# Performance work log

Hardware: AMD Instinct MI355X
Metric: run time of the kernel (lower is better)

Reference implementation:

```python
"""One inference step (DEPTH layers) of a hybrid causal decoder, for a prompt group and a sample group sharing weights.

Layer: h = RMSNorm(x); one combined input projection h @ w_in is partitioned into
  differential-attention q (4 heads x 2 maps x 64), k (4 x 2 x 64), v (4 x 128),
  multi-scale pooling input u (4 groups x 64, windows 2/4/8/16, trailing),
  memory cross-attention queries (4 heads x 64) and three per-channel gate logits (3 x D_MODEL).
Each branch is projected to D_MODEL, merged by sigmoid gates, then one output projection; residual add.
Then x += ConvFFN(RMSNorm(x)) with a causal depthwise conv (width 3) on the gate path.
After the trunk: final RMSNorm. T5 relative-position bias (32 buckets x 4 heads, shared by all layers)
is added to both softmax maps of differential attention.

Inputs: x_prompt (BATCH, SEQ, D), x_sample (DEC_BATCH, DEC_SEQ, D), mem_prompt (BATCH, 256, D),
  cache_k / cache_v (DEPTH, N_PHYS, PAGE_SIZE, 4, 128) paged, page_table (DEC_BATCH, N_PAGES) int32,
  state_pool (DEPTH, DEC_BATCH, 15, 256), state_ffn_conv (DEPTH, DEC_BATCH, 2, D_FF),
  cache_mem_k / cache_mem_v (DEPTH, DEC_BATCH, 256, 4, 64), then weights.
Returns the tuple
  (y_prompt (BATCH, SEQ, D), y_sample (DEC_BATCH, DEC_SEQ, D),
   new_k_prompt (DEPTH, BATCH, SEQ, 4, 128), new_v_prompt (DEPTH, BATCH, SEQ, 4, 128),
   new_k_sample (DEPTH, DEC_BATCH, DEC_SEQ, 4, 128), new_v_sample (DEPTH, DEC_BATCH, DEC_SEQ, 4, 128),
   new_pool_prompt (DEPTH, BATCH, 15, 256), new_pool_sample (DEPTH, DEC_BATCH, 15, 256),
   new_conv_prompt (DEPTH, BATCH, 2, D_FF), new_conv_sample (DEPTH, DEC_BATCH, 2, D_FF),
   new_mem_k_prompt (DEPTH, BATCH, 256, 4, 64), new_mem_v_prompt (DEPTH, BATCH, 256, 4, 64)).
K/V rows are returned in row layout (rows, heads, 128) matching the trailing dims of the paged cache.
"""
import math
import jax, jax.numpy as jnp
from jax import lax
import numpy as np

D_MODEL = 1024
BATCH = 8
SEQ = 2048
DEPTH = 1
DEC_BATCH = 128
DEC_SEQ = 8
PAST_LEN = 2048
PAGE_SIZE = 128

N_DIFF_HEADS = 4
DIFF_HEAD_DIM = 64
DIFF_V_DIM = 2 * DIFF_HEAD_DIM
ATTN_WIDTH = N_DIFF_HEADS * DIFF_V_DIM
POOL_WINDOWS = (2, 4, 8, 16)
N_POOL_GROUPS = len(POOL_WINDOWS)
POOL_GROUP_DIM = 64
POOL_WIDTH = N_POOL_GROUPS * POOL_GROUP_DIM
POOL_STATE = max(POOL_WINDOWS) - 1
N_MEM_HEADS = 4
MEM_HEAD_DIM = 64
MEM_WIDTH = N_MEM_HEADS * MEM_HEAD_DIM
N_MEM = 256
N_BRANCHES = 3
D_FF = 2816
CONV_WIDTH = 3
N_BUCKETS = 32
MAX_DISTANCE = 128
Q_BLOCK = 128
EPS = 1e-6
NEG_INF = -1e30
IN_SIZES = (N_DIFF_HEADS * 2 * DIFF_HEAD_DIM, N_DIFF_HEADS * 2 * DIFF_HEAD_DIM, ATTN_WIDTH,
            POOL_WIDTH, MEM_WIDTH, N_BRANCHES * D_MODEL)
D_IN = sum(IN_SIZES)
IN_SPLITS = tuple(int(s) for s in np.cumsum(IN_SIZES)[:-1])


def rmsnorm(x, g):
    xf = x.astype(jnp.float32)
    y = xf * lax.rsqrt(jnp.mean(xf * xf, axis=-1, keepdims=True) + EPS)
    return (y * g.astype(jnp.float32)).astype(x.dtype)


def lambda_init(layer_idx):
    return 0.8 - 0.6 * math.exp(-0.3 * layer_idx)


def rel_bucket(rel):
    n = jnp.maximum(rel, 0)
    max_exact = N_BUCKETS // 2
    nf = jnp.maximum(n, 1).astype(jnp.float32)
    large = max_exact + (jnp.log(nf / max_exact) / math.log(MAX_DISTANCE / max_exact)
                         * (N_BUCKETS - max_exact)).astype(jnp.int32)
    large = jnp.minimum(large, N_BUCKETS - 1)
    return jnp.where(n < max_exact, n, large)


def diff_attn_block(qb, qpos_b, k, v, k_pos, rel_bias, lam):
    s = jnp.einsum('bqhcd,bkhcd->bchqk', qb.astype(jnp.float32), k.astype(jnp.float32)) * (DIFF_HEAD_DIM ** -0.5)
    rel = qpos_b[:, None] - k_pos[None, :]
    bias = jnp.transpose(rel_bias.astype(jnp.float32)[rel_bucket(rel)], (2, 0, 1))
    s = jnp.where(rel[None, None, None] >= 0, s + bias[None, None], NEG_INF)
    p = jax.nn.softmax(s, axis=-1)
    a = p[:, 0] - lam * p[:, 1]
    return jnp.einsum('bhqk,bkhe->bqhe', a, v.astype(jnp.float32))


def diff_attention(q, k, v, q_pos, k_pos, rel_bias, lam):
    B, Q = q.shape[0], q.shape[1]
    blk = Q_BLOCK if Q % Q_BLOCK == 0 else Q
    nb = Q // blk
    qb = jnp.moveaxis(q.reshape(B, nb, blk, N_DIFF_HEADS, 2, DIFF_HEAD_DIM), 1, 0)
    pb = q_pos.reshape(nb, blk)
    out = lax.map(lambda a: diff_attn_block(a[0], a[1], k, v, k_pos, rel_bias, lam), (qb, pb))
    return jnp.moveaxis(out, 0, 1).reshape(B, Q, N_DIFF_HEADS, DIFF_V_DIM)


def pool_mixer(u, prefix, pos, w_grp, scale):
    B, L, _ = u.shape
    P = prefix.shape[1]
    ext = jnp.concatenate([prefix, u], axis=1)
    c = jnp.pad(jnp.cumsum(ext.astype(jnp.float32), axis=1), ((0, 0), (1, 0), (0, 0)))
    means = []
    for gi, w in enumerate(POOL_WINDOWS):
        sl = slice(gi * POOL_GROUP_DIM, (gi + 1) * POOL_GROUP_DIM)
        win_sum = c[:, P + 1:P + 1 + L, sl] - c[:, P + 1 - w:P + 1 - w + L, sl]
        cnt = jnp.minimum(pos + 1, w).astype(jnp.float32)[None, :, None]
        means.append(win_sum / cnt)
    d = (jnp.concatenate(means, axis=-1) - u.astype(jnp.float32)).reshape(B, L, N_POOL_GROUPS, POOL_GROUP_DIM)
    y = jnp.einsum('blgc,gcd->blgd', d, w_grp.astype(jnp.float32)).reshape(B, L, POOL_WIDTH)
    y = y * scale.astype(jnp.float32)
    return y.astype(u.dtype), ext[:, ext.shape[1] - P:]


def mem_kv(mem, g, w):
    Bm, M, _ = mem.shape
    k, v = jnp.split(rmsnorm(mem, g) @ w, 2, axis=-1)
    return (k.reshape(Bm, M, N_MEM_HEADS, MEM_HEAD_DIM), v.reshape(Bm, M, N_MEM_HEADS, MEM_HEAD_DIM))


def conv_ffn(h, prefix, w_gate, w_up, conv_w, conv_b, w_down):
    L = h.shape[1]
    g = h @ w_gate
    u = h @ w_up
    ext = jnp.concatenate([prefix, g], axis=1)
    gc = conv_b
    for j in range(CONV_WIDTH):
        gc = gc + conv_w[j] * ext[:, j:j + L]
    f = (jax.nn.gelu(gc) * u) @ w_down
    return f, ext[:, ext.shape[1] - (CONV_WIDTH - 1):]


def layer(x, pos, k_past, v_past, k_pos, pool_prefix, conv_prefix, mem_k, mem_v, prm, rel_bias, lam_init):
    (norm1_g, w_in, lam_q1, lam_k1, lam_q2, lam_k2, subln_g, w_pool_grp, pool_scale,
     w_br_attn, w_br_pool, w_br_mem, w_out, norm2_g, w_ffn_gate, w_ffn_up,
     ffn_conv_w, ffn_conv_b, w_ffn_down) = prm
    B, L, _ = x.shape
    h = rmsnorm(x, norm1_g)
    q, k, v, u, qm, gl = jnp.split(h @ w_in, IN_SPLITS, axis=-1)
    q = q.reshape(B, L, N_DIFF_HEADS, 2, DIFF_HEAD_DIM)
    k = k.reshape(B, L, N_DIFF_HEADS, 2 * DIFF_HEAD_DIM)
    v = v.reshape(B, L, N_DIFF_HEADS, DIFF_V_DIM)
    k_all = k if k_past is None else jnp.concatenate([k_past.astype(k.dtype), k], axis=1)
    v_all = v if v_past is None else jnp.concatenate([v_past.astype(v.dtype), v], axis=1)
    K = k_all.shape[1]
    f32 = jnp.float32
    lam = (jnp.exp(jnp.sum(lam_q1.astype(f32) * lam_k1.astype(f32)))
           - jnp.exp(jnp.sum(lam_q2.astype(f32) * lam_k2.astype(f32))) + lam_init)
    o = diff_attention(q, k_all.reshape(B, K, N_DIFF_HEADS, 2, DIFF_HEAD_DIM), v_all, pos, k_pos, rel_bias, lam)
    o = (rmsnorm(o, subln_g) * (1.0 - lam_init)).astype(x.dtype).reshape(B, L, ATTN_WIDTH)
    pool_out, pool_state = pool_mixer(u, pool_prefix.astype(u.dtype), pos, w_pool_grp, pool_scale)
    qm = qm.reshape(B, L, N_MEM_HEADS, MEM_HEAD_DIM)
    sm = jnp.einsum('bqhd,bmhd->bhqm', qm.astype(f32), mem_k.astype(f32)) * (MEM_HEAD_DIM ** -0.5)
    pm = jax.nn.softmax(sm, axis=-1)
    om = jnp.einsum('bhqm,bmhd->bqhd', pm, mem_v.astype(f32)).astype(x.dtype).reshape(B, L, MEM_WIDTH)
    ga, gb, gm = jnp.split(jax.nn.sigmoid(gl), N_BRANCHES, axis=-1)
    merged = ga * (o @ w_br_attn) + gb * (pool_out @ w_br_pool) + gm * (om @ w_br_mem)
    x = x + merged @ w_out
    f, conv_state = conv_ffn(rmsnorm(x, norm2_g), conv_prefix.astype(x.dtype), w_ffn_gate, w_ffn_up,
                             ffn_conv_w, ffn_conv_b, w_ffn_down)
    x = x + f
    return x, k, v, pool_state, conv_state


def setup_inputs(seed: int = 0) -> dict:
    key = jax.random.key(seed)
    ks = jax.random.split(key, 40)
    n_pages = PAST_LEN // PAGE_SIZE
    n_phys = (DEC_BATCH * n_pages * 5) // 4
    nrm = lambda i, shape, s=1.0: jax.random.normal(ks[i], shape, jnp.float32) * s
    gain = lambda i, shape: 1.0 + 0.02 * jax.random.normal(ks[i], shape, jnp.float32)
    kv_shape = (DEPTH, n_phys, PAGE_SIZE, N_DIFF_HEADS, 2 * DIFF_HEAD_DIM)
    page_table = jax.random.permutation(ks[5], n_phys)[:DEC_BATCH * n_pages].reshape(DEC_BATCH, n_pages).astype(jnp.int32)
    return {
        'x_prompt': nrm(0, (BATCH, SEQ, D_MODEL)),
        'x_sample': nrm(1, (DEC_BATCH, DEC_SEQ, D_MODEL)),
        'mem_prompt': nrm(2, (BATCH, N_MEM, D_MODEL)),
        'cache_k': nrm(3, kv_shape),
        'cache_v': nrm(4, kv_shape),
        'page_table': page_table,
        'state_pool': nrm(6, (DEPTH, DEC_BATCH, POOL_STATE, POOL_WIDTH)),
        'state_ffn_conv': nrm(7, (DEPTH, DEC_BATCH, CONV_WIDTH - 1, D_FF)),
        'cache_mem_k': nrm(8, (DEPTH, DEC_BATCH, N_MEM, N_MEM_HEADS, MEM_HEAD_DIM)),
        'cache_mem_v': nrm(9, (DEPTH, DEC_BATCH, N_MEM, N_MEM_HEADS, MEM_HEAD_DIM)),
        'norm1_g': gain(10, (DEPTH, D_MODEL)),
        'w_in': nrm(11, (DEPTH, D_MODEL, D_IN), D_MODEL ** -0.5),
        'lam_q1': nrm(12, (DEPTH, DIFF_HEAD_DIM), 0.1),
        'lam_k1': nrm(13, (DEPTH, DIFF_HEAD_DIM), 0.1),
        'lam_q2': nrm(14, (DEPTH, DIFF_HEAD_DIM), 0.1),
        'lam_k2': nrm(15, (DEPTH, DIFF_HEAD_DIM), 0.1),
        'subln_g': gain(16, (DEPTH, DIFF_V_DIM)),
        'w_pool_grp': nrm(17, (DEPTH, N_POOL_GROUPS, POOL_GROUP_DIM, POOL_GROUP_DIM), POOL_GROUP_DIM ** -0.5),
        'pool_scale': 1.0 + 0.1 * nrm(18, (DEPTH, POOL_WIDTH)),
        'w_br_attn': nrm(19, (DEPTH, ATTN_WIDTH, D_MODEL), ATTN_WIDTH ** -0.5),
        'w_br_pool': nrm(20, (DEPTH, POOL_WIDTH, D_MODEL), POOL_WIDTH ** -0.5),
        'w_br_mem': nrm(21, (DEPTH, MEM_WIDTH, D_MODEL), MEM_WIDTH ** -0.5),
        'mem_norm_g': gain(22, (DEPTH, D_MODEL)),
        'w_mem_kv': nrm(23, (DEPTH, D_MODEL, 2 * MEM_WIDTH), D_MODEL ** -0.5),
        'w_out': nrm(24, (DEPTH, D_MODEL, D_MODEL), D_MODEL ** -0.5),
        'norm2_g': gain(25, (DEPTH, D_MODEL)),
        'w_ffn_gate': nrm(26, (DEPTH, D_MODEL, D_FF), D_MODEL ** -0.5),
        'w_ffn_up': nrm(27, (DEPTH, D_MODEL, D_FF), D_MODEL ** -0.5),
        'ffn_conv_w': nrm(28, (DEPTH, CONV_WIDTH, D_FF), CONV_WIDTH ** -0.5),
        'ffn_conv_b': nrm(29, (DEPTH, D_FF), 0.01),
        'w_ffn_down': nrm(30, (DEPTH, D_FF, D_MODEL), D_FF ** -0.5),
        'rel_bias': nrm(31, (N_BUCKETS, N_DIFF_HEADS), 0.5),
        'final_norm_g': gain(32, (D_MODEL,)),
    }


def reference(x_prompt, x_sample, mem_prompt, cache_k, cache_v, page_table, state_pool, state_ffn_conv,
              cache_mem_k, cache_mem_v, norm1_g, w_in, lam_q1, lam_k1, lam_q2, lam_k2, subln_g,
              w_pool_grp, pool_scale, w_br_attn, w_br_pool, w_br_mem, mem_norm_g, w_mem_kv, w_out,
              norm2_g, w_ffn_gate, w_ffn_up, ffn_conv_w, ffn_conv_b, w_ffn_down, rel_bias, final_norm_g):
    B, S, _ = x_prompt.shape
    DB, DS, _ = x_sample.shape
    n_pages = page_table.shape[1]
    page = cache_k.shape[2]
    past = n_pages * page
    pos_p = jnp.arange(S, dtype=jnp.int32)
    pos_s = past + jnp.arange(DS, dtype=jnp.int32)
    kpos_s = jnp.arange(past + DS, dtype=jnp.int32)
    xp, xs = x_prompt, x_sample
    kp_l, vp_l, ks_l, vs_l, poolp_l, pools_l, convp_l, convs_l, mkp_l, mvp_l = ([] for _ in range(10))
    for l in range(DEPTH):
        lam_init = lambda_init(l)
        prm = (norm1_g[l], w_in[l], lam_q1[l], lam_k1[l], lam_q2[l], lam_k2[l], subln_g[l], w_pool_grp[l],
               pool_scale[l], w_br_attn[l], w_br_pool[l], w_br_mem[l], w_out[l], norm2_g[l], w_ffn_gate[l],
               w_ffn_up[l], ffn_conv_w[l], ffn_conv_b[l], w_ffn_down[l])
        mk_p, mv_p = mem_kv(mem_prompt, mem_norm_g[l], w_mem_kv[l])
        pool0 = jnp.zeros((B, POOL_STATE, POOL_WIDTH), xp.dtype)
        conv0 = jnp.zeros((B, CONV_WIDTH - 1, D_FF), xp.dtype)
        xp, kp, vp, poolp, convp = layer(xp, pos_p, None, None, pos_p, pool0, conv0, mk_p, mv_p,
                                         prm, rel_bias, lam_init)
        k_past = cache_k[l][page_table].reshape(DB, past, N_DIFF_HEADS, 2 * DIFF_HEAD_DIM)
        v_past = cache_v[l][page_table].reshape(DB, past, N_DIFF_HEADS, DIFF_V_DIM)
        xs, ks_, vs_, pools, convs = layer(xs, pos_s, k_past, v_past, kpos_s, state_pool[l], state_ffn_conv[l],
                                           cache_mem_k[l], cache_mem_v[l], prm, rel_bias, lam_init)
        kp_l.append(kp); vp_l.append(vp); ks_l.append(ks_); vs_l.append(vs_)
        poolp_l.append(poolp); pools_l.append(pools); convp_l.append(convp); convs_l.append(convs)
        mkp_l.append(mk_p); mvp_l.append(mv_p)
    y_prompt = rmsnorm(xp, final_norm_g)
    y_sample = rmsnorm(xs, final_norm_g)
    return (y_prompt, y_sample, jnp.stack(kp_l), jnp.stack(vp_l), jnp.stack(ks_l), jnp.stack(vs_l),
            jnp.stack(poolp_l), jnp.stack(pools_l), jnp.stack(convp_l), jnp.stack(convs_l),
            jnp.stack(mkp_l), jnp.stack(mvp_l))
```

## Files before the change

kernel.hip:

```cpp
#include <hip/hip_runtime.h>
#include <cstdio>
#include <cstdint>

#define LAS __attribute__((address_space(3)))
#define GAS __attribute__((address_space(1)))
typedef unsigned short bf16;
typedef short bf16x8 __attribute__((ext_vector_type(8)));
typedef short s16x4 __attribute__((ext_vector_type(4)));
typedef float f32x4 __attribute__((ext_vector_type(4)));
typedef float f32x2 __attribute__((ext_vector_type(2)));
typedef unsigned u32x4 __attribute__((ext_vector_type(4)));
typedef unsigned u32x2 __attribute__((ext_vector_type(2)));
typedef GAS unsigned gu32;

constexpr int D = 1024, MP = 16384, MS = 1024, MT = MP + MS, MM = 2048, MA = MT + MM;
constexpr int SEQ = 2048, NB = 8, DB = 128, DS = 8, NPAGES = 16;
constexpr int DFF = 2816, NW1 = 5632, NGU = 5632;
constexpr float EPS = 1e-6f, LOG2E = 1.4426950408889634f, QSCALE = 0.125f * 1.4426950408889634f, NEGB = -1e30f;
constexpr float LAM_INIT = 0.2f;
constexpr size_t O_YP = 0, O_YS = 16777216, O_KP = 17825792, O_VP = 26214400, O_KS = 34603008, O_VS = 35127296,
                 O_POOLP = 35651584, O_POOLS = 35682304, O_CONVP = 36173824, O_CONVS = 36218880, O_MK = 36939776, O_MV = 37464064, O_END = 37988352;
constexpr size_t MiB = 1u << 20;
constexpr size_t WS_CTL = 0, CTL_ZERO_BYTES = 1 * MiB;
constexpr size_t WS_W1T = 2 * MiB, WS_WBR = 13 * MiB, WS_WOUT = 15 * MiB, WS_WGU = 17 * MiB, WS_WD = 28 * MiB;
constexpr size_t WS_XN = 34 * MiB, WS_QB = 72 * MiB, WS_KB = 89 * MiB, WS_VB = 106 * MiB, WS_QMB = 123 * MiB, WS_U = 132 * MiB, WS_G = 149 * MiB;
constexpr size_t WS_MKB = 251 * MiB, WS_MVB = 252 * MiB, WS_BR = 253 * MiB, WS_TMP = 287 * MiB, WS_MG = 355 * MiB, WS_X1 = 389 * MiB, WS_A2 = 457 * MiB;
constexpr size_t WS_SS = 491 * MiB, WS_GG = 493 * MiB, WS_UU = 587 * MiB, WS_ACT = 681 * MiB, WS_X2 = 775 * MiB, WS_END = 843 * MiB;
constexpr int CW_BAR = 4096;

__device__ __forceinline__ unsigned pk2(float lo, float hi) { unsigned r; asm("v_cvt_pk_bf16_f32 %0, %1, %2" : "=v"(r) : "v"(lo), "v"(hi)); return r; }
__device__ __forceinline__ float bflo(unsigned w) { return __builtin_bit_cast(float, w << 16); }
__device__ __forceinline__ float bfhi(unsigned w) { return __builtin_bit_cast(float, w & 0xffff0000u); }
template <int CTRL> __device__ __forceinline__ float dppx(float v) { return __builtin_bit_cast(float, __builtin_amdgcn_update_dpp(0, __builtin_bit_cast(int, v), CTRL, 0xf, 0xf, true)); }
#define SWAP16(v, a, b) unsigned a = __builtin_bit_cast(unsigned, v), b = a; asm("" : "+v"(b)); { auto r_ = __builtin_amdgcn_permlane16_swap(a, b, false, false); a = r_[0]; b = r_[1]; }
#define SWAP32(v, a, b) unsigned a = __builtin_bit_cast(unsigned, v), b = a; asm("" : "+v"(b)); { auto r_ = __builtin_amdgcn_permlane32_swap(a, b, false, false); a = r_[0]; b = r_[1]; }
__device__ __forceinline__ float sum16(float v) { SWAP16(v, a, b); return __builtin_bit_cast(float, a) + __builtin_bit_cast(float, b); }
__device__ __forceinline__ float sum32(float v) { SWAP32(v, a, b); return __builtin_bit_cast(float, a) + __builtin_bit_cast(float, b); }
__device__ __forceinline__ float max16(float v) { SWAP16(v, a, b); return fmaxf(__builtin_bit_cast(float, a), __builtin_bit_cast(float, b)); }
__device__ __forceinline__ float max32(float v) { SWAP32(v, a, b); return fmaxf(__builtin_bit_cast(float, a), __builtin_bit_cast(float, b)); }
__device__ __forceinline__ float sum_g4(float v) { return sum32(sum16(v)); }
__device__ __forceinline__ float max_g4(float v) { return max32(max16(v)); }
__device__ __forceinline__ float wave_sum(float v) {
    v += dppx<0xB1>(v); v += dppx<0x4E>(v); v += dppx<0x141>(v); v += dppx<0x140>(v);
    return sum_g4(v);
}
__device__ __forceinline__ float fexp2(float x) { return __builtin_amdgcn_exp2f(x); }
__device__ __forceinline__ float frcp(float x) { return __builtin_amdgcn_rcpf(x); }
__device__ __forceinline__ float frsq(float x) { return __builtin_amdgcn_rsqf(x); }

namespace pg8 {
constexpr int BM = 256, BK = 64, HALF = 128, HTB = HALF * BK * 2, STAGE_BYTES = 8 * HTB, NXCD = 8, WGM = 8;
__host__ __device__ __forceinline__ int lds_byte(int r, int c) { const int st = (r >> 4) * 2 + (c >> 5), rr = r & 15, cc = c & 31, ob = rr * 64 + cc * 2; return st * 1024 + (ob ^ (((ob >> 9) & 1) << 5)); }
__host__ __device__ __forceinline__ void stage_rc(int b, int& R, int& C) { const int st = b / 1024, sb = b % 1024, swz = sb ^ (((sb >> 9) & 1) << 5); R = (st >> 1) * 16 + swz / 64; C = (st & 1) * 32 + (swz % 64) / 2; }
__host__ __device__ __forceinline__ int perm32(int rho) { const int n = rho >> 4, i = rho & 15; return 8 * (i >> 2) + 4 * n + (i & 3); }

struct Unit { int pm, pn; };
struct Gemm { const bf16* A; const bf16* Bt; int K, lda, ldb; };

struct StaticOrder {
    int nM, nN, nwg, G, c;
    __device__ void init(int M, int N, int G_, int c_) { nM = M / BM; nN = N / BM; nwg = nM * nN; G = G_; c = c_; }
    __device__ bool next(int i, Unit& u) const {
        const long L = (long)i * G + c; if (L >= nwg) return false;
        int wgid = (int)L; { const int q = nwg / NXCD, r = nwg % NXCD, xcd = wgid % NXCD, off = wgid / NXCD; wgid = (xcd < r ? xcd * (q + 1) : r * (q + 1) + (xcd - r) * q) + off; }
        const int nig = WGM * nN, gid = wgid / nig, fm = gid * WGM, gsz = (nM - fm) < WGM ? (nM - fm) : WGM;
        u.pm = fm + ((wgid % nig) % gsz); u.pn = (wgid % nig) / gsz; return true;
    }
    __device__ __forceinline__ void a_ready(const Unit&) const {}
    __device__ __forceinline__ void done(const Unit&) const {}
};
struct Order1 {
    StaticOrder so; int G, c;
    __device__ void init(int G_, int c_) { so.init(MT, 5120, G_, c_); G = G_; c = c_; }
    __device__ bool next(int i, Unit& u) const {
        const long L = (long)i * G + c;
        if (L < so.nwg) return so.next(i, u);
        const int e = (int)(L - so.nwg); if (e >= 16) return false;
        u.pm = 68 + (e >> 1); u.pn = 20 + (e & 1); return true;
    }
    __device__ __forceinline__ void a_ready(const Unit&) const {}
    __device__ __forceinline__ void done(const Unit&) const {}
};

template <class Epi, class Sched>
__device__ __forceinline__ void gemm_phase(LAS unsigned char* lds, const Gemm g, const Sched& S, const Epi& E, const int tid) {
    const int wid = __builtin_amdgcn_readfirstlane(tid >> 6), lane = tid & 63, wr = wid >> 2, wc = wid & 3, fr = lane & 15, fq = lane >> 4;
    const int K = g.K, nt = K / BK;
    unsigned voffA[2], voffB[2];
#pragma unroll
    for (int i = 0; i < 2; ++i) { int R, C; stage_rc(tid * 16 + i * 8192, R, C); const int Rb = Epi::PERM ? ((R & ~31) + perm32(R & 31)) : R;
        voffA[i] = (unsigned)(R * g.lda + C) * 2u; voffB[i] = (unsigned)(Rb * g.ldb + C) * 2u; }
    const size_t kstep = (size_t)(BK * 2);
    const size_t hstepA = (size_t)HALF * g.lda * 2, hstepB = (size_t)HALF * g.ldb * 2;
    const size_t tstepA = 2 * hstepA, tstepB = 2 * hstepB;
    const unsigned ldsw = (unsigned)wid * 1024u;
    const int aoff = lds_byte(wr * 64 + fr, fq * 8), boff = lds_byte(wc * 32 + fr, fq * 8);
#define PG8_SA(b, h) (((b) * 2 + (h)) * HTB)
#define PG8_SB(b, h) ((4 + (b) * 2 + (h)) * HTB)
#define PG8_STAGE(bufoff, gbase, voff) do { _Pragma("unroll") for (int _i = 0; _i < 2; ++_i) \
        __builtin_amdgcn_global_load_lds((const unsigned*)((const char*)(gbase) + (voff)[_i]), (LAS unsigned*)(lds + (bufoff) + ldsw + _i * 8192), 16, 0, 0); } while (0)
#define PG8_LDA(dst, b, h) do { _Pragma("unroll") for (int m = 0; m < 4; ++m) _Pragma("unroll") for (int k = 0; k < 2; ++k) dst[m][k] = *(const LAS bf16x8*)(lds + PG8_SA(b, h) + aoff + m * 2048 + k * 1024); } while (0)
#define PG8_LDB(dst, b, h) do { _Pragma("unroll") for (int n = 0; n < 2; ++n) _Pragma("unroll") for (int k = 0; k < 2; ++k) dst[n][k] = *(const LAS bf16x8*)(lds + PG8_SB(b, h) + boff + n * 2048 + k * 1024); } while (0)
#define PG8_MMA(ai, bj, At, Bt) do { __builtin_amdgcn_s_setprio(1); _Pragma("unroll") for (int m = 0; m < 4; ++m) _Pragma("unroll") for (int n = 0; n < 2; ++n) _Pragma("unroll") for (int k = 0; k < 2; ++k) \
        acc[ai][bj][m][n] = __builtin_amdgcn_mfma_f32_16x16x32_bf16(Bt[n][k], At[m][k], acc[ai][bj][m][n], 0, 0, 0); __builtin_amdgcn_s_setprio(0); } while (0)
#define PG8_WAIT_V(n) asm volatile("s_waitcnt vmcnt(" #n ")" ::: "memory")
#define PG8_WAIT_L(n) asm volatile("s_waitcnt lgkmcnt(" #n ")" ::: "memory")
#define PG8_BAR __builtin_amdgcn_s_barrier()
#define PG8_SCHED __builtin_amdgcn_sched_barrier(0)
    Unit cur, nxt; int ui = 0;
    if (!S.next(0, cur)) return;
    f32x4 acc[2][2][4][2];
#pragma unroll
    for (int a = 0; a < 2; ++a)
#pragma unroll
        for (int b = 0; b < 2; ++b)
#pragma unroll
            for (int m = 0; m < 4; ++m)
#pragma unroll
                for (int n = 0; n < 2; ++n) acc[a][b][m][n] = (f32x4){0.f, 0.f, 0.f, 0.f};
    bf16x8 At[4][2], B0[2][2], B1[2][2];
    const char* cA = (const char*)g.A + (size_t)cur.pm * tstepA; const char* cB = (const char*)g.Bt + (size_t)cur.pn * tstepB;
    S.a_ready(cur);
    PG8_STAGE(PG8_SB(0, 0), cB, voffB); PG8_STAGE(PG8_SB(0, 1), cB + hstepB, voffB); PG8_STAGE(PG8_SA(0, 0), cA, voffA); PG8_STAGE(PG8_SA(0, 1), cA + hstepA, voffA);
    if (wr == 1) PG8_BAR;
    PG8_WAIT_V(2); PG8_BAR;
    PG8_STAGE(PG8_SB(1, 0), cB + kstep, voffB); PG8_STAGE(PG8_SA(1, 0), cA + kstep, voffA); PG8_STAGE(PG8_SB(1, 1), cB + hstepB + kstep, voffB);
    PG8_WAIT_V(6); PG8_BAR;
    for (;;) {
        const bool has_next = S.next(ui + 1, nxt);
        const char* nA = has_next ? (const char*)g.A + (size_t)nxt.pm * tstepA : cA; const char* nB = has_next ? (const char*)g.Bt + (size_t)nxt.pn * tstepB : cB;
        for (int t = 0; t < nt; t += 2) {
            const bool last = (t == nt - 2);
            const char* a1 = cA + (size_t)(t + 1) * kstep;
            const char* a2 = last ? nA : cA + (size_t)(t + 2) * kstep; const char* b2 = last ? nB : cB + (size_t)(t + 2) * kstep;
            const char* a3 = a2 + kstep; const char* b3 = b2 + kstep;
            if (last && has_next) S.a_ready(nxt);
            PG8_LDB(B0, 0, 0); PG8_LDB(B1, 0, 1); PG8_SCHED; PG8_LDA(At, 0, 0); PG8_STAGE(PG8_SA(1, 1), a1 + hstepA, voffA);
            PG8_WAIT_V(8); PG8_WAIT_L(0); PG8_BAR; PG8_MMA(0, 0, At, B0); PG8_MMA(0, 1, At, B1); PG8_BAR; PG8_SCHED;
            PG8_LDA(At, 0, 1); PG8_STAGE(PG8_SB(0, 0), b2, voffB); PG8_STAGE(PG8_SB(0, 1), b2 + hstepB, voffB); PG8_STAGE(PG8_SA(0, 0), a2, voffA);
            PG8_WAIT_V(8); PG8_WAIT_L(0); PG8_BAR; PG8_MMA(1, 0, At, B0); PG8_MMA(1, 1, At, B1); PG8_BAR; PG8_SCHED;
            PG8_LDB(B0, 1, 0); PG8_LDB(B1, 1, 1); PG8_SCHED; PG8_LDA(At, 1, 0); PG8_STAGE(PG8_SA(0, 1), a2 + hstepA, voffA);
            PG8_WAIT_V(8); PG8_WAIT_L(0); PG8_BAR; PG8_MMA(0, 0, At, B0); PG8_MMA(0, 1, At, B1); PG8_BAR; PG8_SCHED;
            PG8_LDA(At, 1, 1); PG8_STAGE(PG8_SB(1, 0), b3, voffB); PG8_STAGE(PG8_SB(1, 1), b3 + hstepB, voffB); PG8_STAGE(PG8_SA(1, 0), a3, voffA);
            PG8_WAIT_V(8); PG8_WAIT_L(0); PG8_BAR; PG8_MMA(1, 0, At, B0); PG8_MMA(1, 1, At, B1); PG8_BAR; PG8_SCHED;
        }
        if (wr == 0) PG8_BAR;
        E(acc, cur, wr, wc, fr, fq); S.done(cur);
        if (!has_next) break;
#pragma unroll
        for (int a = 0; a < 2; ++a)
#pragma unroll
            for (int b = 0; b < 2; ++b)
#pragma unroll
                for (int m = 0; m < 4; ++m)
#pragma unroll
                    for (int n = 0; n < 2; ++n) acc[a][b][m][n] = (f32x4){0.f, 0.f, 0.f, 0.f};
        cur = nxt; cA = nA; cB = nB; ++ui;
        if (wr == 1) PG8_BAR;
    }
    PG8_WAIT_V(0);
    PG8_BAR;
#undef PG8_SA
#undef PG8_SB
#undef PG8_STAGE
#undef PG8_LDA
#undef PG8_LDB
#undef PG8_MMA
#undef PG8_WAIT_V
#undef PG8_WAIT_L
#undef PG8_BAR
#undef PG8_SCHED
}

typedef f32x4 Acc[2][2][4][2];

struct Epi1 {
    static constexpr bool PERM = true;
    bf16 *Qb, *Kb, *Vb, *QMb, *G, *MKb, *MVb; float* U; float* out;
    __device__ __forceinline__ void operator()(const Acc& acc, const Unit& u, int wr, int wc, int fr, int fq) const {
        asm volatile("" : "+v"(fr), "+v"(fq));
        const int pn = u.pn, pm = u.pm;
        bf16* bd = nullptr; int bld = 0; float* fd = nullptr; int fld = 0; float sc = 1.f; bool sig = false;
        if (pm >= 68) { const size_t r0 = (size_t)(pm - 68) * 256; bld = 256; fld = 256;
            if (pn == 20) { bd = MKb + r0 * 256; fd = out + O_MK + r0 * 256; } else { bd = MVb + r0 * 256; fd = out + O_MV + r0 * 256; } }
        else {
            const bool smp = pm >= 64; const size_t r0 = (size_t)pm * 256, f0 = smp ? (size_t)(pm - 64) * 256 : r0;
            if (pn < 2) { bd = Qb + r0 * 512 + pn * 256; bld = 512; sc = QSCALE; }
            else if (pn < 4) { bd = Kb + r0 * 512 + (pn - 2) * 256; bld = 512; fd = out + (smp ? O_KS : O_KP) + f0 * 512 + (pn - 2) * 256; fld = 512; }
            else if (pn < 6) { bd = Vb + r0 * 512 + (pn - 4) * 256; bld = 512; fd = out + (smp ? O_VS : O_VP) + f0 * 512 + (pn - 4) * 256; fld = 512; }
            else if (pn == 6) { fd = U + r0 * 256; fld = 256; }
            else if (pn == 7) { bd = QMb + r0 * 256; bld = 256; sc = QSCALE; }
            else { bd = G + r0 * 3072 + (pn - 8) * 256; bld = 3072; sig = true; }
        }
        const int cl = wc * 32 + 8 * fq;
#pragma unroll
        for (int ai = 0; ai < 2; ++ai)
#pragma unroll
            for (int m = 0; m < 4; ++m) { const size_t rr = (size_t)(128 * ai + 64 * wr + 16 * m + fr);
#pragma unroll
                for (int bj = 0; bj < 2; ++bj) { f32x4 v0 = acc[ai][bj][m][0], v1 = acc[ai][bj][m][1];
                    if (fd) { float* p = fd + rr * fld + 128 * bj + cl; *(f32x4*)p = v0; *(f32x4*)(p + 4) = v1; }
                    if (bd) {
                        if (sig) {
#pragma unroll
                            for (int j = 0; j < 4; ++j) { v0[j] = frcp(1.f + fexp2(-LOG2E * v0[j])); v1[j] = frcp(1.f + fexp2(-LOG2E * v1[j])); } }
                        v0 = v0 * sc; v1 = v1 * sc;
                        u32x4 w; w.x = pk2(v0[0], v0[1]); w.y = pk2(v0[2], v0[3]); w.z = pk2(v1[0], v1[1]); w.w = pk2(v1[2], v1[3]);
                        *(u32x4*)(bd + rr * bld + 128 * bj + cl) = w; } } }
    }
};

template <int MODE> struct Epi3 {
    static constexpr bool PERM = true;
    const bf16* G; float* TMP; bf16* MG;
    __device__ __forceinline__ void operator()(const Acc& acc, const Unit& u, int wr, int wc, int fr, int fq) const {
        asm volatile("" : "+v"(fr), "+v"(fq));
        const size_t row0 = (size_t)u.pm * 256; const int col0 = u.pn * 256 + wc * 32 + 8 * fq;
#pragma unroll
        for (int ai = 0; ai < 2; ++ai)
#pragma unroll
            for (int m = 0; m < 4; ++m) { const size_t r = row0 + (size_t)(128 * ai + 64 * wr + 16 * m + fr);
#pragma unroll
                for (int bj = 0; bj < 2; ++bj) { const int c = col0 + 128 * bj;
                    const u32x4 gw = *(const u32x4*)(G + r * 3072 + c);
                    f32x4 a0 = acc[ai][bj][m][0], a1 = acc[ai][bj][m][1];
                    a0[0] *= bflo(gw.x); a0[1] *= bfhi(gw.x); a0[2] *= bflo(gw.y); a0[3] *= bfhi(gw.y);
                    a1[0] *= bflo(gw.z); a1[1] *= bfhi(gw.z); a1[2] *= bflo(gw.w); a1[3] *= bfhi(gw.w);
                    float* tp = TMP + r * 1024 + c;
                    if (MODE >= 1) { a0 = a0 + *(const f32x4*)tp; a1 = a1 + *(const f32x4*)(tp + 4); }
                    if (MODE <= 1) { *(f32x4*)tp = a0; *(f32x4*)(tp + 4) = a1; }
                    else { u32x4 w; w.x = pk2(a0[0], a0[1]); w.y = pk2(a0[2], a0[3]); w.z = pk2(a1[0], a1[1]); w.w = pk2(a1[2], a1[3]); *(u32x4*)(MG + r * 1024 + c) = w; } }
                asm volatile("" ::: "memory"); }
    }
};

struct Epi4 {
    static constexpr bool PERM = true;
    const float *xp, *xs, *g2; float* X1; bf16* A2; float* SS;
    __device__ __forceinline__ void operator()(const Acc& acc, const Unit& u, int wr, int wc, int fr, int fq) const {
        asm volatile("" : "+v"(fr), "+v"(fq));
        const int pm = u.pm, pn = u.pn; const size_t row0 = (size_t)pm * 256;
        const float* xsrc = pm >= 64 ? xs + (size_t)(pm - 64) * 256 * 1024 : xp + row0 * 1024;
        const int col0 = pn * 256 + wc * 32 + 8 * fq;
        f32x4 gg[2][2];
#pragma unroll
        for (int bj = 0; bj < 2; ++bj)
#pragma unroll
            for (int n = 0; n < 2; ++n) gg[bj][n] = *(const f32x4*)(g2 + col0 + 128 * bj + 4 * n);
#pragma unroll
        for (int ai = 0; ai < 2; ++ai)
#pragma unroll
            for (int m = 0; m < 4; ++m) { const size_t rr = (size_t)(128 * ai + 64 * wr + 16 * m + fr); float s = 0.f;
#pragma unroll
                for (int bj = 0; bj < 2; ++bj) { const int c = col0 + 128 * bj;
                    const float* xr = xsrc + rr * 1024 + c;
                    const f32x4 v0 = *(const f32x4*)xr + acc[ai][bj][m][0], v1 = *(const f32x4*)(xr + 4) + acc[ai][bj][m][1];
                    float* xo = X1 + (row0 + rr) * 1024 + c; *(f32x4*)xo = v0; *(f32x4*)(xo + 4) = v1;
                    s += (v0[0] * v0[0] + v0[1] * v0[1]) + (v0[2] * v0[2] + v0[3] * v0[3]) + (v1[0] * v1[0] + v1[1] * v1[1]) + (v1[2] * v1[2] + v1[3] * v1[3]);
                    const f32x4 h0 = v0 * gg[bj][0], h1 = v1 * gg[bj][1];
                    u32x4 w; w.x = pk2(h0[0], h0[1]); w.y = pk2(h0[2], h0[3]); w.z = pk2(h1[0], h1[1]); w.w = pk2(h1[2], h1[3]);
                    *(u32x4*)(A2 + (row0 + rr) * 1024 + c) = w; }
                s = sum_g4(s);
                if (fq == 0) SS[(row0 + rr) * 16 + pn * 4 + wc] = s;
                asm volatile("" ::: "memory"); }
    }
};

struct Epi5 {
    static constexpr bool PERM = true;
    const float* SS; bf16 *GG, *UU; float* out;
    __device__ __forceinline__ void operator()(const Acc& acc, const Unit& u, int wr, int wc, int fr, int fq) const {
        asm volatile("" : "+v"(fr), "+v"(fq));
        const size_t row0 = (size_t)u.pm * 256; const int ch0 = u.pn * 128 + wc * 32 + 8 * fq;
#pragma unroll
        for (int ai = 0; ai < 2; ++ai)
#pragma unroll
            for (int m = 0; m < 4; ++m) { const size_t r = row0 + (size_t)(128 * ai + 64 * wr + 16 * m + fr);
                const f32x4* sp = (const f32x4*)(SS + r * 16); const f32x4 s0 = sp[0], s1 = sp[1], s2 = sp[2], s3 = sp[3];
                const float ss = ((s0[0] + s0[1]) + (s0[2] + s0[3])) + ((s1[0] + s1[1]) + (s1[2] + s1[3])) + ((s2[0] + s2[1]) + (s2[2] + s2[3])) + ((s3[0] + s3[1]) + (s3[2] + s3[3]));
                const float rstd = frsq(ss * (1.f / 1024.f) + EPS);
                const f32x4 g0 = acc[ai][0][m][0] * rstd, g1 = acc[ai][0][m][1] * rstd, u0 = acc[ai][1][m][0] * rstd, u1 = acc[ai][1][m][1] * rstd;
                u32x4 w; w.x = pk2(g0[0], g0[1]); w.y = pk2(g0[2], g0[3]); w.z = pk2(g1[0], g1[1]); w.w = pk2(g1[2], g1[3]);
                *(u32x4*)(GG + r * DFF + ch0) = w;
                w.x = pk2(u0[0], u0[1]); w.y = pk2(u0[2], u0[3]); w.z = pk2(u1[0], u1[1]); w.w = pk2(u1[2], u1[3]);
                *(u32x4*)(UU + r * DFF + ch0) = w;
                const int ri = (int)r;
                if (ri < MP) { const int t = ri & (SEQ - 1); if (t >= SEQ - 2) { float* p = out + O_CONVP + ((size_t)(ri >> 11) * 2 + (t - (SEQ - 2))) * DFF + ch0; *(f32x4*)p = g0; *(f32x4*)(p + 4) = g1; } }
                else { const int rs = ri - MP, q = rs & 7; if (q >= 6) { float* p = out + O_CONVS + ((size_t)(rs >> 3) * 2 + (q - 6)) * DFF + ch0; *(f32x4*)p = g0; *(f32x4*)(p + 4) = g1; } }
                asm volatile("" ::: "memory"); }
    }
};

struct Epi6 {
    static constexpr bool PERM = true;
    const float* X1; float* X2;
    __device__ __forceinline__ void operator()(const Acc& acc, const Unit& u, int wr, int wc, int fr, int fq) const {
        asm volatile("" : "+v"(fr), "+v"(fq));
        const size_t row0 = (size_t)u.pm * 256; const int col0 = u.pn * 256 + wc * 32 + 8 * fq;
#pragma unroll
        for (int ai = 0; ai < 2; ++ai)
#pragma unroll
            for (int m = 0; m < 4; ++m) { const size_t r = row0 + (size_t)(128 * ai + 64 * wr + 16 * m + fr);
#pragma unroll
                for (int bj = 0; bj < 2; ++bj) { const size_t o = r * 1024 + col0 + 128 * bj;
                    const f32x4 v0 = *(const f32x4*)(X1 + o) + acc[ai][bj][m][0], v1 = *(const f32x4*)(X1 + o + 4) + acc[ai][bj][m][1];
                    *(f32x4*)(X2 + o) = v0; *(f32x4*)(X2 + o + 4) = v1; }
                asm volatile("" ::: "memory"); }
    }
};
}

#define XB_TMO      128
#define XB_XCNT(j)  (256  + 64 * (j))
#define XB_XSUB(j)  (1280 + 64 * (j))
#define XB_XGEN(j)  (2304 + 64 * (j))
#define XB_TOP      3328
#define XB_TOPGEN   3392
#define XCD_BAR_WORDS 3456
#define XB_SPIN_CAP (1u << 18)
__device__ __forceinline__ unsigned xb_ld(unsigned* p)              { return __hip_atomic_load(p, __ATOMIC_RELAXED, __HIP_MEMORY_SCOPE_AGENT); }
__device__ __forceinline__ unsigned xb_add(unsigned* p, unsigned v) { return __hip_atomic_fetch_add(p, v, __ATOMIC_RELAXED, __HIP_MEMORY_SCOPE_AGENT); }
__device__ __forceinline__ unsigned xb_xcc_id() { return (unsigned)__builtin_amdgcn_s_getreg((3 << 11) | 20) & 0xFu; }
#define XB_SPIN(cond, bar) do { unsigned _sp = 0; while (cond) { __builtin_amdgcn_s_sleep(1); \
    if ((++_sp & 255u) == 0u) { if (xb_ld(&(bar)[XB_TMO])) break; if (_sp > XB_SPIN_CAP) { atomicAdd(&(bar)[XB_TMO], 1u); break; } } } } while (0)
struct XcdBarrier { unsigned* bar; unsigned x; volatile LAS unsigned* st; };
__device__ __forceinline__ XcdBarrier xcd_barrier_post(unsigned* bar, volatile LAS unsigned* st) {
    XcdBarrier b; b.bar = bar; b.x = xb_xcc_id(); b.st = st;
    if (threadIdx.x == 0) (void)xb_add(&bar[XB_XCNT(b.x)], 1u);
    return b;
}
__device__ __forceinline__ void xcd_barrier_complete(unsigned* bar, unsigned x, unsigned& nloc, unsigned& nx) {
    const unsigned G = gridDim.x * gridDim.y * gridDim.z;
    unsigned sum, cnt, mine, sp = 0u;
    for (;;) {
        sum = 0u; cnt = 0u; mine = 0u;
#pragma unroll
        for (unsigned j = 0; j < 16; ++j) { const unsigned c = xb_ld(&bar[XB_XCNT(j)]); sum += c; cnt += (c > 0u) ? 1u : 0u; mine = (j == x) ? c : mine; }
        if (sum == G) break;
        __builtin_amdgcn_s_sleep(1);
        if ((++sp & 255u) == 0u) { if (xb_ld(&bar[XB_TMO])) break; if (sp > XB_SPIN_CAP) { atomicAdd(&bar[XB_TMO], 1u); break; } }
    }
    nloc = mine > 0u ? mine : 1u; nx = cnt > 0u ? cnt : 1u;
}
__device__ __forceinline__ void xcd_barrier(const XcdBarrier& b) {
    asm volatile("s_waitcnt vmcnt(0)" ::: "memory");
    __syncthreads();
    if (threadIdx.x == 0) {
        unsigned* bar = b.bar;
        __builtin_amdgcn_s_waitcnt(0);
        unsigned nloc = b.st[0], nx = b.st[1];
        if (nloc == 0u) { xcd_barrier_complete(bar, b.x, nloc, nx); b.st[0] = nloc; b.st[1] = nx; }
        const unsigned old = xb_add(&bar[XB_XSUB(b.x)], 1u);
        const unsigned gen = old / nloc;
        if (old + 1u == (gen + 1u) * nloc) {
            __builtin_amdgcn_fence(__ATOMIC_RELEASE, "agent");
            asm volatile("s_waitcnt vmcnt(0)" ::: "memory");
            const unsigned og = xb_add(&bar[XB_TOP], 1u);
            const unsigned tg = og / nx;
            if (og + 1u == (tg + 1u) * nx) xb_add(&bar[XB_TOPGEN], 1u);
            else XB_SPIN(xb_ld(&bar[XB_TOPGEN]) == tg, bar);
            __builtin_amdgcn_fence(__ATOMIC_ACQUIRE, "agent");
            xb_add(&bar[XB_XGEN(b.x)], 1u);
            asm volatile("s_waitcnt vmcnt(0)" ::: "memory");
        } else {
            XB_SPIN(xb_ld(&bar[XB_XGEN(b.x)]) == gen, bar);
            __builtin_amdgcn_fence(__ATOMIC_ACQUIRE, "agent");
            asm volatile("s_waitcnt vmcnt(0)" ::: "memory");
        }
    }
    __syncthreads();
}

constexpr int NWAVES = 8, NTHR = 512;
constexpr int RING_BYTES = 131072, LDSCTL_OFF = RING_BYTES, MISC_OFF = LDSCTL_OFF + 320, LDS_BYTES = 147456;
struct Args { const void* in[33]; float* out; unsigned char* ws; };

__device__ __forceinline__ void p0_transpose_item(const float* W, int N, bf16* WT, int ldt, int koff, int row_off, int mode, LAS float* scr, int item, int lane) {
    const int nblk = N / 32, kb = item / nblk, nb = item % nblk, k0 = 64 * kb, n0 = 32 * nb;
#pragma unroll 8
    for (int i = 0; i < 32; ++i) { const int kk = 2 * i + (lane >> 5); scr[kk * 33 + (lane & 31)] = W[(size_t)(k0 + kk) * N + n0 + (lane & 31)]; }
    asm volatile("s_waitcnt lgkmcnt(0)" ::: "memory");
    const int c = lane & 7;
    const int rbase = mode == 0 ? row_off + n0 : (256 * (n0 >> 7) + (n0 & 127) + (mode == 2 ? 128 : 0));
#pragma unroll
    for (int j = 0; j < 4; ++j) { const int n = (lane >> 3) + 8 * j; const LAS float* s = scr + (8 * c) * 33 + n;
        u32x4 o; o.x = pk2(s[0 * 33], s[1 * 33]); o.y = pk2(s[2 * 33], s[3 * 33]); o.z = pk2(s[4 * 33], s[5 * 33]); o.w = pk2(s[6 * 33], s[7 * 33]);
        *(u32x4*)(WT + (size_t)(rbase + n) * ldt + koff + k0 + 8 * c) = o; }
    asm volatile("s_waitcnt lgkmcnt(0)" ::: "memory");
}
__device__ __forceinline__ void rms_row_to_bf16(const float* xrow, const float* gain, bf16* orow, int lane) {
    const f32x4* xr = (const f32x4*)xrow + lane; const f32x4* gr = (const f32x4*)gain + lane;
    f32x4 v[4]; float s = 0.f;
#pragma unroll
    for (int j = 0; j < 4; ++j) { v[j] = xr[64 * j]; s += (v[j][0] * v[j][0] + v[j][1] * v[j][1]) + (v[j][2] * v[j][2] + v[j][3] * v[j][3]); }
    const float rstd = frsq(wave_sum(s) * (1.f / 1024.f) + EPS);
    u32x2* o8 = (u32x2*)orow + lane;
#pragma unroll
    for (int j = 0; j < 4; ++j) { const f32x4 gv = gr[64 * j]; u32x2 w; w.x = pk2(v[j][0] * rstd * gv[0], v[j][1] * rstd * gv[1]); w.y = pk2(v[j][2] * rstd * gv[2], v[j][3] * rstd * gv[3]); o8[64 * j] = w; }
}

template <int NMAP, int VD, bool CAUSAL>
__device__ __forceinline__ void flash_unit(LAS unsigned char* kv, const LAS float* T2h, const bf16* Qp, int qld, const bf16* Kp, int kld, const bf16* Vp, int vld,
                                           int NT, int qpos0, f32x4 (&O)[NMAP][VD / 16], float (&lsum)[NMAP], int tid, int wave, int lane) {
    constexpr int KROW = NMAP * 128, KPITCH = KROW + 32, VROW = VD * 2, VPITCH = VROW + 32, KBYTES = 64 * KPITCH, VBYTES = 64 * VPITCH, STG = KBYTES + VBYTES;
    constexpr int KCPR = KROW / 16, VCPR = VROW / 16, NKC = 64 * KCPR / NTHR, NVC = 64 * VCPR / NTHR, NDG = VD / 16;
    const int l16 = lane & 15, g = lane >> 4;
    bf16x8 qf[NMAP][2];
#pragma unroll
    for (int c = 0; c < NMAP; ++c)
#pragma unroll
        for (int ks = 0; ks < 2; ++ks) qf[c][ks] = *(const bf16x8*)(Qp + (size_t)(16 * wave + l16) * qld + c * 64 + ks * 32 + g * 8);
    float mrow[NMAP];
#pragma unroll
    for (int c = 0; c < NMAP; ++c) { mrow[c] = NEGB; lsum[c] = 0.f;
#pragma unroll
        for (int dg = 0; dg < NDG; ++dg) O[c][dg] = (f32x4){0.f, 0.f, 0.f, 0.f}; }
    u32x4 kr[NKC], vr[NVC];
    int krow[NKC], kch[NKC], vrow[NVC], vch[NVC];
#pragma unroll
    for (int i = 0; i < NKC; ++i) { const int idx = tid + i * NTHR; krow[i] = idx / KCPR; kch[i] = idx % KCPR; }
#pragma unroll
    for (int i = 0; i < NVC; ++i) { const int idx = tid + i * NTHR; vrow[i] = idx / VCPR; vch[i] = idx % VCPR; }
#define FL_GLOAD(t) do { _Pragma("unroll") for (int i = 0; i < NKC; ++i) kr[i] = *(const u32x4*)(Kp + (size_t)(64 * (t) + krow[i]) * kld + kch[i] * 8); \
                         _Pragma("unroll") for (int i = 0; i < NVC; ++i) vr[i] = *(const u32x4*)(Vp + (size_t)(64 * (t) + vrow[i]) * vld + vch[i] * 8); } while (0)
#define FL_LSTORE(buf) do { _Pragma("unroll") for (int i = 0; i < NKC; ++i) *(LAS u32x4*)(kv + (buf) * STG + krow[i] * KPITCH + kch[i] * 16) = kr[i]; \
                            _Pragma("unroll") for (int i = 0; i < NVC; ++i) *(LAS u32x4*)(kv + (buf) * STG + KBYTES + vrow[i] * VPITCH + vch[i] * 16) = vr[i]; } while (0)
    FL_GLOAD(0); FL_LSTORE(0);
    __syncthreads();
    const int qw0 = qpos0 + 16 * wave;
    for (int t = 0; t < NT; ++t) {
        const int buf = t & 1;
        if (t + 1 < NT) FL_GLOAD(t + 1);
        if (!CAUSAL || 64 * t <= qw0 + 15) {
            const LAS unsigned char* Kt = kv + buf * STG; const LAS unsigned char* Vt = Kt + KBYTES;
            f32x4 S[NMAP][4];
#pragma unroll
            for (int c = 0; c < NMAP; ++c)
#pragma unroll
                for (int kg = 0; kg < 4; ++kg) { f32x4 a = (f32x4){0.f, 0.f, 0.f, 0.f};
#pragma unroll
                    for (int ks = 0; ks < 2; ++ks) { const bf16x8 kf = *(const LAS bf16x8*)(Kt + (16 * kg + l16) * KPITCH + c * 128 + ks * 64 + g * 16);
                        a = __builtin_amdgcn_mfma_f32_16x16x32_bf16(kf, qf[c][ks], a, 0, 0, 0); }
                    S[c][kg] = a; }
            if (CAUSAL) {
                if (qw0 - (64 * t + 63) >= 128) { const float bfar = T2h[255];
#pragma unroll
                    for (int c = 0; c < NMAP; ++c)
#pragma unroll
                        for (int kg = 0; kg < 4; ++kg) S[c][kg] = S[c][kg] + bfar;
                } else {
#pragma unroll
                    for (int kg = 0; kg < 4; ++kg)
#pragma unroll
                        for (int i = 0; i < 4; ++i) { const int rel = (qw0 + l16) - (64 * t + 16 * kg + 4 * g + i); const float bb = T2h[rel < 0 ? 0 : (rel > 255 ? 255 : rel)];
#pragma unroll
                            for (int c = 0; c < NMAP; ++c) S[c][kg][i] = rel < 0 ? NEGB : S[c][kg][i] + bb; }
                }
            }
            bf16x8 pf[NMAP][2];
#pragma unroll
            for (int c = 0; c < NMAP; ++c) {
                float mx = S[c][0][0];
#pragma unroll
                for (int kg = 0; kg < 4; ++kg)
#pragma unroll
                    for (int i = 0; i < 4; ++i) mx = fmaxf(mx, S[c][kg][i]);
                mx = max_g4(mx);
                const float mn = fmaxf(mrow[c], mx), alpha = fexp2(mrow[c] - mn); mrow[c] = mn;
                float ps = 0.f;
#pragma unroll
                for (int kg = 0; kg < 4; ++kg)
#pragma unroll
                    for (int i = 0; i < 4; ++i) { const float p = fexp2(S[c][kg][i] - mn); S[c][kg][i] = p; ps += p; }
                lsum[c] = lsum[c] * alpha + ps;
#pragma unroll
                for (int dg = 0; dg < NDG; ++dg) O[c][dg] = O[c][dg] * alpha;
#pragma unroll
                for (int s = 0; s < 2; ++s) { u32x4 w; w.x = pk2(S[c][2 * s][0], S[c][2 * s][1]); w.y = pk2(S[c][2 * s][2], S[c][2 * s][3]);
                    w.z = pk2(S[c][2 * s + 1][0], S[c][2 * s + 1][1]); w.w = pk2(S[c][2 * s + 1][2], S[c][2 * s + 1][3]); pf[c][s] = __builtin_bit_cast(bf16x8, w); }
            }
#pragma unroll
            for (int dg = 0; dg < NDG; ++dg)
#pragma unroll
                for (int s = 0; s < 2; ++s) {
                    const LAS unsigned char* vp = Vt + (32 * s + 4 * g + (l16 >> 2)) * VPITCH + dg * 32 + (l16 & 3) * 8;
                    const s16x4 lo = __builtin_bit_cast(s16x4, __builtin_amdgcn_ds_read_tr16_b64_v4i16((LAS s16x4*)vp));
                    const s16x4 hi = __builtin_bit_cast(s16x4, __builtin_amdgcn_ds_read_tr16_b64_v4i16((LAS s16x4*)(vp + 16 * VPITCH)));
                    const bf16x8 vf = (bf16x8){lo[0], lo[1], lo[2], lo[3], hi[0], hi[1], hi[2], hi[3]};
#pragma unroll
                    for (int c = 0; c < NMAP; ++c) O[c][dg] = __builtin_amdgcn_mfma_f32_16x16x32_bf16(vf, pf[c][s], O[c][dg], 0, 0, 0);
                }
        }
        if (t + 1 < NT) FL_LSTORE(buf ^ 1);
        __syncthreads();
    }
#pragma unroll
    for (int c = 0; c < NMAP; ++c) { lsum[c] = sum_g4(lsum[c]); }
#undef FL_GLOAD
#undef FL_LSTORE
}

template <bool DIFF>
__device__ __forceinline__ void decode_item(LAS unsigned char* sm, const LAS float* T2h, int b, int h, const float* Kc, const float* Vc, const int* ptab,
                                            const bf16* Qrows  , int qld, const bf16* Knew, const bf16* Vnew  ,
                                            float lam, const float* subg, bf16* outp  , int tid, int wave, int lane) {
    constexpr int NG = DIFF ? 16 : 2, NKS = DIFF ? 4 : 2, NDG = DIFF ? 8 : 4, NS = NG / 2, VD = NDG * 16;
    asm volatile("" : "+v"(lane));
    const int l16 = lane & 15, g = lane >> 4, qn = l16 & 7, cn = l16 >> 3;
    bf16x8 qf[NKS];
#pragma unroll
    for (int ks = 0; ks < NKS; ++ks) {
        const bool on = DIFF ? (cn == (ks >> 1)) : (cn == 0);
        const bf16x8 z = (bf16x8){0, 0, 0, 0, 0, 0, 0, 0};
        const bf16x8 v = *(const bf16x8*)(Qrows + (size_t)qn * qld + 32 * ks + 8 * g);
        qf[ks] = on ? v : z;
    }
    int phys[2] = {0, 0};
    if (DIFF) { phys[0] = ptab[b * NPAGES + 2 * wave]; phys[1] = ptab[b * NPAGES + 2 * wave + 1]; }
    f32x4 S[NG + 1];
    f32x4 kb[2][2 * NKS];
#define DEC_KPTR(gi) (DIFF ? Kc + ((size_t)phys[(gi) >> 3] * 128 + 16 * ((gi) & 7) + l16) * 512 + h * 128 + 8 * g \
                           : Kc + ((size_t)(b * 256 + 32 * wave + 16 * (gi) + l16) * 4 + h) * 64 + 8 * g)
#define DEC_KLOAD(gi, dst) do { const float* kp_ = DEC_KPTR(gi); _Pragma("unroll") for (int ks = 0; ks < NKS; ++ks) { dst[2 * ks] = *(const f32x4*)(kp_ + 32 * ks); dst[2 * ks + 1] = *(const f32x4*)(kp_ + 32 * ks + 4); } } while (0)
    DEC_KLOAD(0, kb[0]);
#pragma unroll
    for (int gi = 0; gi < NG; ++gi) {
        if (gi + 1 < NG) DEC_KLOAD(gi + 1, kb[(gi + 1) & 1]);
        asm volatile("" ::: "memory");
        f32x4 a = (f32x4){0.f, 0.f, 0.f, 0.f};
#pragma unroll
        for (int ks = 0; ks < NKS; ++ks) { const f32x4 x0 = kb[gi & 1][2 * ks], x1 = kb[gi & 1][2 * ks + 1];
            u32x4 w; w.x = pk2(x0[0], x0[1]); w.y = pk2(x0[2], x0[3]); w.z = pk2(x1[0], x1[1]); w.w = pk2(x1[2], x1[3]);
            a = __builtin_amdgcn_mfma_f32_16x16x32_bf16(__builtin_bit_cast(bf16x8, w), qf[ks], a, 0, 0, 0); }
        S[gi] = a;
    }
#undef DEC_KLOAD
#undef DEC_KPTR
    S[NG] = (f32x4){NEGB, NEGB, NEGB, NEGB};
    if (DIFF) {
#pragma unroll
        for (int gi = 0; gi < NG; ++gi) {
            if (wave < 7 || gi < 8) { const float bfar = T2h[255]; S[gi] = S[gi] + bfar; }
            else {
#pragma unroll
                for (int i = 0; i < 4; ++i) { int rel = 2048 + qn - (256 * wave + 16 * gi + 4 * g + i); rel = rel > 255 ? 255 : rel; S[gi][i] += T2h[rel]; } }
        }
        if (wave == 0) {
            const int jr = l16 < 8 ? l16 : 7;
            f32x4 a = (f32x4){0.f, 0.f, 0.f, 0.f};
#pragma unroll
            for (int ks = 0; ks < NKS; ++ks) { const bf16x8 kf = *(const bf16x8*)(Knew + (size_t)jr * 512 + 32 * ks + 8 * g);
                a = __builtin_amdgcn_mfma_f32_16x16x32_bf16(kf, qf[ks], a, 0, 0, 0); }
#pragma unroll
            for (int i = 0; i < 4; ++i) { const int j = 4 * g + i; const int rel = qn - j; a[i] = (j < 8 && rel >= 0) ? a[i] + T2h[rel < 0 ? 0 : rel] : NEGB; }
            S[NG] = a;
        }
    }
    float mx = S[0][0];
#pragma unroll
    for (int gi = 0; gi < NG + 1; ++gi) { if (gi == NG && !DIFF) continue;
#pragma unroll
        for (int i = 0; i < 4; ++i) mx = fmaxf(mx, S[gi][i]); }
    mx = max_g4(mx);
    float ps = 0.f;
#pragma unroll
    for (int gi = 0; gi < NG + 1; ++gi) { if (gi == NG && !DIFF) continue;
#pragma unroll
        for (int i = 0; i < 4; ++i) { const float p = fexp2(S[gi][i] - mx); S[gi][i] = p; ps += p; } }
    ps = sum_g4(ps);
    f32x4 O[NDG];
#pragma unroll
    for (int dg = 0; dg < NDG; ++dg) O[dg] = (f32x4){0.f, 0.f, 0.f, 0.f};
    constexpr int VRS = DIFF ? 512 : 256;
    constexpr int NVB = NS * (NDG / 4);
    float vb[2][32];
#define DEC_VPTR(s) (DIFF ? Vc + ((size_t)phys[(s) >> 2] * 128 + 32 * ((s) & 3) + 4 * g) * 512 + h * 128 + l16 \
                          : Vc + ((size_t)(b * 256 + 32 * wave + 4 * g) * 4 + h) * 64 + l16)
#define DEC_VLOAD(bt, dst) do { const float* vp_ = DEC_VPTR((bt) / (NDG / 4)) + 64 * ((bt) % (NDG / 4)); _Pragma("unroll") for (int d4 = 0; d4 < 4; ++d4) _Pragma("unroll") for (int j = 0; j < 4; ++j) { \
        dst[8 * d4 + j] = vp_[(size_t)j * VRS + 16 * d4]; dst[8 * d4 + 4 + j] = vp_[(size_t)(16 + j) * VRS + 16 * d4]; } } while (0)
    DEC_VLOAD(0, vb[0]);
#pragma unroll
    for (int bt = 0; bt < NVB; ++bt) {
        if (bt + 1 < NVB) DEC_VLOAD(bt + 1, vb[(bt + 1) & 1]);
        asm volatile("" ::: "memory");
        const int s = bt / (NDG / 4), dgh = bt % (NDG / 4);
        u32x4 pw; pw.x = pk2(S[2 * s][0], S[2 * s][1]); pw.y = pk2(S[2 * s][2], S[2 * s][3]); pw.z = pk2(S[2 * s + 1][0], S[2 * s + 1][1]); pw.w = pk2(S[2 * s + 1][2], S[2 * s + 1][3]);
        const bf16x8 pf = __builtin_bit_cast(bf16x8, pw);
#pragma unroll
        for (int d4 = 0; d4 < 4; ++d4) { const float* x = &vb[bt & 1][8 * d4];
            u32x4 w; w.x = pk2(x[0], x[1]); w.y = pk2(x[2], x[3]); w.z = pk2(x[4], x[5]); w.w = pk2(x[6], x[7]);
            O[4 * dgh + d4] = __builtin_amdgcn_mfma_f32_16x16x32_bf16(__builtin_bit_cast(bf16x8, w), pf, O[4 * dgh + d4], 0, 0, 0); }
    }
#undef DEC_VLOAD
#undef DEC_VPTR
    if (DIFF && wave == 0) {
        u32x4 pw; pw.x = pk2(S[NG][0], S[NG][1]); pw.y = pk2(S[NG][2], S[NG][3]); pw.z = 0u; pw.w = 0u;
        const bf16x8 pf = __builtin_bit_cast(bf16x8, pw);
#pragma unroll
        for (int dg = 0; dg < NDG; ++dg) {
            unsigned short x[4];
#pragma unroll
            for (int j = 0; j < 4; ++j) { int kj = 4 * g + j; kj = kj < 8 ? kj : 7; x[j] = Vnew[(size_t)kj * 512 + 16 * dg + l16]; }
            u32x4 w; w.x = (unsigned)x[0] | ((unsigned)x[1] << 16); w.y = (unsigned)x[2] | ((unsigned)x[3] << 16); w.z = 0u; w.w = 0u;
            O[dg] = __builtin_amdgcn_mfma_f32_16x16x32_bf16(__builtin_bit_cast(bf16x8, w), pf, O[dg], 0, 0, 0);
        }
    }
    LAS float* OC = (LAS float*)sm; LAS float* ML = (LAS float*)(sm + 8 * 16 * VD * 4);
#pragma unroll
    for (int dg = 0; dg < NDG; ++dg) *(LAS f32x4*)(OC + (wave * 16 + l16) * VD + 16 * dg + 4 * g) = O[dg];
    if (g == 0) { ML[(wave * 16 + l16) * 2] = mx; ML[(wave * 16 + l16) * 2 + 1] = ps; }
    __syncthreads();
    {
        constexpr int DPL = VD / 64;
        const int q = wave;
        float o[DPL];
#pragma unroll
        for (int e = 0; e < DPL; ++e) o[e] = 0.f;
#pragma unroll
        for (int c = 0; c < (DIFF ? 2 : 1); ++c) { const int n = c * 8 + q;
            float M = NEGB;
#pragma unroll
            for (int w = 0; w < 8; ++w) M = fmaxf(M, ML[(w * 16 + n) * 2]);
            float L = 0.f, acc[DPL];
#pragma unroll
            for (int e = 0; e < DPL; ++e) acc[e] = 0.f;
#pragma unroll
            for (int w = 0; w < 8; ++w) { const float f = fexp2(ML[(w * 16 + n) * 2] - M); L += ML[(w * 16 + n) * 2 + 1] * f;
#pragma unroll
                for (int e = 0; e < DPL; ++e) acc[e] += OC[(w * 16 + n) * VD + DPL * lane + e] * f; }
            const float il = 1.f / L;
#pragma unroll
            for (int e = 0; e < DPL; ++e) o[e] += (c == 0 ? 1.f : -lam) * acc[e] * il;
        }
        if (DIFF) {
            const float ss = wave_sum(o[0] * o[0] + o[DPL - 1] * o[DPL - 1]);
            const float r = frsq(ss * (1.f / 128.f) + EPS) * (1.f - LAM_INIT);
            const unsigned w = pk2(o[0] * r * subg[DPL * lane], o[DPL - 1] * r * subg[DPL * lane + DPL - 1]);
            *(unsigned*)(outp + (size_t)q * 1024 + 2 * lane) = w;
        } else {
            const unsigned short v = (unsigned short)(pk2(o[0], 0.f) & 0xffffu);
            outp[(size_t)q * 1024 + lane] = v;
        }
    }
    __syncthreads();
}

#define x_prompt ((const float*)KA(0))
#define x_sample ((const float*)KA(1))
#define mem_prompt ((const float*)KA(2))
#define cache_k ((const float*)KA(3))
#define cache_v ((const float*)KA(4))
#define page_table ((const int*)KA(5))
#define state_pool ((const float*)KA(6))
#define state_conv ((const float*)KA(7))
#define cache_mem_k ((const float*)KA(8))
#define cache_mem_v ((const float*)KA(9))
#define norm1_g ((const float*)KA(10))
#define w_in ((const float*)KA(11))
#define lam_q1 ((const float*)KA(12))
#define lam_k1 ((const float*)KA(13))
#define lam_q2 ((const float*)KA(14))
#define lam_k2 ((const float*)KA(15))
#define subln_g ((const float*)KA(16))
#define w_pool_grp ((const float*)KA(17))
#define pool_scale ((const float*)KA(18))
#define w_br_attn ((const float*)KA(19))
#define w_br_pool ((const float*)KA(20))
#define w_br_mem ((const float*)KA(21))
#define mem_norm_g ((const float*)KA(22))
#define w_mem_kv ((const float*)KA(23))
#define w_out ((const float*)KA(24))
#define norm2_g ((const float*)KA(25))
#define w_ffn_gate ((const float*)KA(26))
#define w_ffn_up ((const float*)KA(27))
#define conv_w ((const float*)KA(28))
#define conv_b ((const float*)KA(29))
#define w_ffn_down ((const float*)KA(30))
#define rel_bias ((const float*)KA(31))
#define final_g ((const float*)KA(32))
#define W1t ((bf16*)(ws + WS_W1T))
#define Wbrt ((bf16*)(ws + WS_WBR))
#define Woutt ((bf16*)(ws + WS_WOUT))
#define Wgut ((bf16*)(ws + WS_WGU))
#define Wdt ((bf16*)(ws + WS_WD))
#define XN ((bf16*)(ws + WS_XN))
#define Qb ((bf16*)(ws + WS_QB))
#define Kb ((bf16*)(ws + WS_KB))
#define Vb ((bf16*)(ws + WS_VB))
#define QMb ((bf16*)(ws + WS_QMB))
#define U ((float*)(ws + WS_U))
#define Gt ((bf16*)(ws + WS_G))
#define MKb ((bf16*)(ws + WS_MKB))
#define MVb ((bf16*)(ws + WS_MVB))
#define BR ((bf16*)(ws + WS_BR))
#define TMP ((float*)(ws + WS_TMP))
#define MG ((bf16*)(ws + WS_MG))
#define X1 ((float*)(ws + WS_X1))
#define A2 ((bf16*)(ws + WS_A2))
#define SS ((float*)(ws + WS_SS))
#define GG ((bf16*)(ws + WS_GG))
#define UU ((bf16*)(ws + WS_UU))
#define ACT ((bf16*)(ws + WS_ACT))
#define X2 ((float*)(ws + WS_X2))
typedef const __attribute__((address_space(4))) unsigned long long* KAP;
#define KA(i) ((void*)ka_l[i])
#define ws ((unsigned char*)KA(34))
#define out ((float*)KA(33))
#define LANE_INIT() do { asm volatile("v_mbcnt_lo_u32_b32 %0, -1, 0\n\tv_mbcnt_hi_u32_b32 %0, -1, %0" : "=v"(lane)); wave = wave_s; tid = wave * 64 + lane; } while (0)
#define PHASE_ARGS() do { ka_l = ka; asm volatile("" : "+s"(ka_l)); LANE_INIT(); gw = vcu * NWAVES + wave; } while (0)
__global__ void __launch_bounds__(NTHR, 2) fwd_kernel(Args args) {
    extern __shared__ __attribute__((aligned(16))) unsigned char lds_raw[];
    LAS unsigned char* lds = (LAS unsigned char*)lds_raw;
    volatile LAS unsigned* MISC = (volatile LAS unsigned*)(lds + MISC_OFF);
    const int wave_s = __builtin_amdgcn_readfirstlane((int)threadIdx.x >> 6);
    int lane, tid, wave; LANE_INIT();
    const int G = gridDim.x; const int bx = blockIdx.x; const int vcu = (G % 8 == 0) ? (bx % 8) * (G / 8) + bx / 8 : bx;
    const KAP ka = (KAP)__builtin_amdgcn_kernarg_segment_ptr();
    KAP ka_l = ka; asm volatile("" : "+s"(ka_l));
    for (int u = tid; u < (LDS_BYTES - LDSCTL_OFF) / 4; u += NTHR) ((LAS unsigned*)(lds + LDSCTL_OFF))[u] = 0u;
    __syncthreads();
    XcdBarrier bar = xcd_barrier_post((unsigned*)(ws + WS_CTL) + CW_BAR, MISC + 8);
    int gw = vcu * NWAVES + wave; const int NGW = G * NWAVES;

    {
        LAS float* scr = (LAS float*)(lds + wave * 16384);
        constexpr int I1 = 16 * 160, I2 = 16 * 16, I3 = 8 * 32, I4 = 4 * 32, I5 = 4 * 32, I6 = 16 * 32, I7 = 16 * 88, I8 = 16 * 88, I9 = 44 * 32;
        constexpr int NITEMS = I1 + I2 + I3 + I4 + I5 + I6 + I7 + I8 + I9;
        for (int it = gw; it < NITEMS; it += NGW) {
            int r = it;
            if (r < I1) { p0_transpose_item(w_in, 5120, W1t, 1024, 0, 0, 0, scr, r, lane); continue; } r -= I1;
            if (r < I2) { p0_transpose_item(w_mem_kv, 512, W1t, 1024, 0, 5120, 0, scr, r, lane); continue; } r -= I2;
            if (r < I3) { p0_transpose_item(w_br_attn, 1024, Wbrt, 1024, 0, 0, 0, scr, r, lane); continue; } r -= I3;
            if (r < I4) { p0_transpose_item(w_br_pool, 1024, Wbrt, 1024, 512, 0, 0, scr, r, lane); continue; } r -= I4;
            if (r < I5) { p0_transpose_item(w_br_mem, 1024, Wbrt, 1024, 768, 0, 0, scr, r, lane); continue; } r -= I5;
            if (r < I6) { p0_transpose_item(w_out, 1024, Woutt, 1024, 0, 0, 0, scr, r, lane); continue; } r -= I6;
            if (r < I7) { p0_transpose_item(w_ffn_gate, DFF, Wgut, 1024, 0, 0, 1, scr, r, lane); continue; } r -= I7;
            if (r < I8) { p0_transpose_item(w_ffn_up, DFF, Wgut, 1024, 0, 0, 2, scr, r, lane); continue; } r -= I8;
            p0_transpose_item(w_ffn_down, 1024, Wdt, DFF, 0, 0, 0, scr, r, lane);
        }
        for (int m = gw; m < MA; m += NGW) {
            const float* src; const float* gain;
            if (m < MP) { src = x_prompt + (size_t)m * D; gain = norm1_g; }
            else if (m < MT) { src = x_sample + (size_t)(m - MP) * D; gain = norm1_g; }
            else { src = mem_prompt + (size_t)(m - MT) * D; gain = mem_norm_g; }
            rms_row_to_bf16(src, gain, XN + (size_t)m * D, lane);
        }
    }
    xcd_barrier(bar); PHASE_ARGS();

    {
        pg8::Gemm g{XN, W1t, 1024, 1024, 1024}; pg8::Order1 S; S.init(G, bx);
        pg8::Epi1 E{Qb, Kb, Vb, QMb, Gt, MKb, MVb, U, out};
        pg8::gemm_phase<pg8::Epi1, pg8::Order1>(lds, g, S, E, tid);
    }
    xcd_barrier(bar); PHASE_ARGS();

    {
        LAS float* T2 = (LAS float*)lds;
        LAS unsigned char* sm = lds + 4096;
        for (int idx = tid; idx < 1024; idx += NTHR) { const int hh = idx >> 8, n = idx & 255;
            int bk = n;
            if (n >= 16) { const float nf = (float)n; int lg = 16 + (int)(logf(nf / 16.f) / 2.0794415416798357f * 16.f); bk = lg < 31 ? lg : 31; }
            T2[idx] = rel_bias[bk * 4 + hh] * LOG2E; }
        const float e1 = wave_sum(lam_q1[lane] * lam_k1[lane]), e2 = wave_sum(lam_q2[lane] * lam_k2[lane]);
        const float lam = expf(e1) - expf(e2) + LAM_INIT;
        __syncthreads();
        const int l16 = lane & 15, g4 = lane >> 4;
        for (int p = vcu; p < 256; p += G) {
            const int bh = p >> 3, s = p & 7, b = bh >> 2, h = bh & 3;
            for (int half = 0; half < 2; ++half) {
                const int qb = half == 0 ? s : 15 - s; const int q0 = 128 * qb; const size_t rb = (size_t)b * SEQ;
                f32x4 O[2][8]; float ls[2];
                flash_unit<2, 128, true>(sm, T2 + h * 256, Qb + (rb + q0) * 512 + h * 128, 512, Kb + rb * 512 + h * 128, 512, Vb + rb * 512 + h * 128, 512,
                                         2 * qb + 2, q0, O, ls, tid, wave, lane);
                const float i0 = 1.f / ls[0], i1 = lam / ls[1];
                float ss = 0.f;
#pragma unroll
                for (int dg = 0; dg < 8; ++dg) { O[0][dg] = O[0][dg] * i0 - O[1][dg] * i1; ss += (O[0][dg][0] * O[0][dg][0] + O[0][dg][1] * O[0][dg][1]) + (O[0][dg][2] * O[0][dg][2] + O[0][dg][3] * O[0][dg][3]); }
                ss = sum_g4(ss);
                const float r = frsq(ss * (1.f / 128.f) + EPS) * (1.f - LAM_INIT);
                bf16* op = BR + (rb + q0 + 16 * wave + l16) * 1024 + h * 128 + 4 * g4;
#pragma unroll
                for (int dg = 0; dg < 8; ++dg) { const f32x4 sg = *(const f32x4*)(subln_g + 16 * dg + 4 * g4); const f32x4 o = O[0][dg] * r * sg;
                    u32x2 w; w.x = pk2(o[0], o[1]); w.y = pk2(o[2], o[3]); *(u32x2*)(op + 16 * dg) = w; }
            }
        }
        for (int it = vcu; it < DB * 4; it += G) {
            const int b = it >> 2, h = it & 3; const size_t r0 = (size_t)MP + (size_t)b * DS;
            decode_item<true>(sm, T2 + h * 256, b, h, cache_k, cache_v, page_table, Qb + r0 * 512 + h * 128, 512, Kb + r0 * 512 + h * 128, Vb + r0 * 512 + h * 128,
                              lam, subln_g, BR + r0 * 1024 + h * 128, tid, wave, lane);
        }
        for (int un = vcu; un < 512; un += G) {
            const int bh = un >> 4, qb = un & 15, b = bh >> 2, h = bh & 3; const size_t rb = (size_t)b * SEQ + 128 * qb;
            f32x4 O[1][4]; float ls[1];
            flash_unit<1, 64, false>(sm, T2, QMb + rb * 256 + h * 64, 256, MKb + (size_t)b * 256 * 256 + h * 64, 256, MVb + (size_t)b * 256 * 256 + h * 64, 256, 4, 0, O, ls, tid, wave, lane);
            const float i0 = 1.f / ls[0];
            bf16* op = BR + (rb + 16 * wave + l16) * 1024 + 768 + h * 64 + 4 * g4;
#pragma unroll
            for (int dg = 0; dg < 4; ++dg) { const f32x4 o = O[0][dg] * i0; u32x2 w; w.x = pk2(o[0], o[1]); w.y = pk2(o[2], o[3]); *(u32x2*)(op + 16 * dg) = w; }
        }
        for (int it = vcu; it < DB * 4; it += G) {
            const int b = it >> 2, h = it & 3; const size_t r0 = (size_t)MP + (size_t)b * DS;
            decode_item<false>(sm, T2, b, h, cache_mem_k, cache_mem_v, page_table, QMb + r0 * 256 + h * 64, 256, nullptr, nullptr, 0.f, subln_g, BR + r0 * 1024 + 768 + h * 64, tid, wave, lane);
        }
        {
            LAS float* E = (LAS float*)sm;
            LAS float* Dt = (LAS float*)(sm + 46 * 1024);
            for (int ti = vcu; ti < MT / 16; ti += G) {
                const bool smp = ti >= MP / 16;
                if (!smp) { const int r0 = 16 * ti, t0 = r0 & (SEQ - 1);
                    for (int idx = tid; idx < 31 * 64; idx += NTHR) { const int j = idx >> 6, c4 = idx & 63; const int t = t0 - 15 + j;
                        f32x4 v = (f32x4){0.f, 0.f, 0.f, 0.f}; if (t >= 0) v = *(const f32x4*)(U + (size_t)(r0 - 15 + j) * 256 + 4 * c4);
                        *(LAS f32x4*)(E + j * 256 + 4 * c4) = v; }
                } else { const int b0 = 2 * (ti - MP / 16);
                    for (int idx = tid; idx < 46 * 64; idx += NTHR) { const int jj = idx >> 6, c4 = idx & 63; const int sq = jj / 23, j = jj % 23; const int b = b0 + sq;
                        const f32x4 v = j < 15 ? *(const f32x4*)(state_pool + ((size_t)b * 15 + j) * 256 + 4 * c4) : *(const f32x4*)(U + ((size_t)MP + (size_t)b * 8 + (j - 15)) * 256 + 4 * c4);
                        *(LAS f32x4*)(E + jj * 256 + 4 * c4) = v; }
                }
                __syncthreads();
                {   const int ch = tid & 255, gi = ch >> 6, w = 2 << gi;
#pragma unroll
                    for (int k = 0; k < 8; ++k) { const int tk = (tid >> 8) + 2 * k;
                        int base, cnt;
                        if (!smp) { base = 15 + tk; const int pos = ((16 * ti) & (SEQ - 1)) + tk; cnt = pos + 1 < w ? pos + 1 : w; }
                        else { base = (tk >> 3) * 23 + 15 + (tk & 7); cnt = w; }
                        float sacc = 0.f;
                        for (int j = 0; j < w; ++j) sacc += E[(base - j) * 256 + ch];
                        Dt[tk * 256 + ch] = sacc / (float)cnt - E[base * 256 + ch]; }
                }
                __syncthreads();
                {   const int och = tid & 255, gi = och >> 6, o = och & 63, th = tid >> 8;
                    float acc[8];
#pragma unroll
                    for (int k = 0; k < 8; ++k) acc[k] = 0.f;
                    const float* wp = w_pool_grp + (size_t)gi * 4096 + o;
                    for (int c = 0; c < 64; c += 4) {
                        const float w0 = wp[(c + 0) * 64], w1 = wp[(c + 1) * 64], w2 = wp[(c + 2) * 64], w3 = wp[(c + 3) * 64];
#pragma unroll
                        for (int k = 0; k < 8; ++k) { const f32x4 dv = *(const LAS f32x4*)(Dt + (8 * th + k) * 256 + gi * 64 + c); acc[k] += dv[0] * w0 + dv[1] * w1 + dv[2] * w2 + dv[3] * w3; }
                    }
                    const float psc = pool_scale[och];
#pragma unroll
                    for (int k = 0; k < 8; ++k) BR[(size_t)(16 * ti + 8 * th + k) * 1024 + 512 + och] = (bf16)(pk2(acc[k] * psc, 0.f) & 0xffffu);
                }
                __syncthreads();
            }
            for (int idx = bx * NTHR + tid; idx < (NB + DB) * 15 * 64; idx += G * NTHR) {
                const int c4 = idx & 63, rj = idx >> 6;
                if (rj < NB * 15) { const int b = rj / 15, j = rj % 15; *(f32x4*)(out + O_POOLP + (size_t)rj * 256 + 4 * c4) = *(const f32x4*)(U + ((size_t)b * SEQ + SEQ - 15 + j) * 256 + 4 * c4); }
                else { const int r2 = rj - NB * 15, b = r2 / 15, j = r2 % 15;
                    const f32x4 v = j < 7 ? *(const f32x4*)(state_pool + ((size_t)b * 15 + 8 + j) * 256 + 4 * c4) : *(const f32x4*)(U + ((size_t)MP + (size_t)b * 8 + (j - 7)) * 256 + 4 * c4);
                    *(f32x4*)(out + O_POOLS + (size_t)r2 * 256 + 4 * c4) = v; }
            }
        }
    }
    xcd_barrier(bar); PHASE_ARGS();

    {
        pg8::StaticOrder S; S.init(MT, 1024, G, bx);
        { pg8::Gemm g{BR, Wbrt, 512, 1024, 1024}; pg8::Epi3<0> E{Gt, TMP, MG}; pg8::gemm_phase<pg8::Epi3<0>, pg8::StaticOrder>(lds, g, S, E, tid); }
        { pg8::Gemm g{BR + 512, Wbrt + 512, 256, 1024, 1024}; pg8::Epi3<1> E{Gt + 1024, TMP, MG}; pg8::gemm_phase<pg8::Epi3<1>, pg8::StaticOrder>(lds, g, S, E, tid); }
        { pg8::Gemm g{BR + 768, Wbrt + 768, 256, 1024, 1024}; pg8::Epi3<2> E{Gt + 2048, TMP, MG}; pg8::gemm_phase<pg8::Epi3<2>, pg8::StaticOrder>(lds, g, S, E, tid); }
    }
    xcd_barrier(bar); PHASE_ARGS();

    {
        pg8::Gemm g{MG, Woutt, 1024, 1024, 1024}; pg8::StaticOrder S; S.init(MT, 1024, G, bx);
        pg8::Epi4 E{x_prompt, x_sample, norm2_g, X1, A2, SS};
        pg8::gemm_phase<pg8::Epi4, pg8::StaticOrder>(lds, g, S, E, tid);
    }
    xcd_barrier(bar); PHASE_ARGS();

    {
        pg8::Gemm g{A2, Wgut, 1024, 1024, 1024}; pg8::StaticOrder S; S.init(MT, NGU, G, bx);
        pg8::Epi5 E{SS, GG, UU, out};
        pg8::gemm_phase<pg8::Epi5, pg8::StaticOrder>(lds, g, S, E, tid);
    }
    xcd_barrier(bar); PHASE_ARGS();

    {
        constexpr int CPR = DFF / 8;
        for (long idx = (long)bx * NTHR + tid; idx < (long)MT * CPR; idx += (long)G * NTHR) {
            const int row = (int)(idx / CPR), ch0 = (int)(idx % CPR) * 8;
            const u32x4 g0w = *(const u32x4*)(GG + (size_t)row * DFF + ch0), uw = *(const u32x4*)(UU + (size_t)row * DFF + ch0);
            float g0[8], g1[8], g2[8], uu[8];
            g0[0] = bflo(g0w.x); g0[1] = bfhi(g0w.x); g0[2] = bflo(g0w.y); g0[3] = bfhi(g0w.y); g0[4] = bflo(g0w.z); g0[5] = bfhi(g0w.z); g0[6] = bflo(g0w.w); g0[7] = bfhi(g0w.w);
            uu[0] = bflo(uw.x); uu[1] = bfhi(uw.x); uu[2] = bflo(uw.y); uu[3] = bfhi(uw.y); uu[4] = bflo(uw.z); uu[5] = bfhi(uw.z); uu[6] = bflo(uw.w); uu[7] = bfhi(uw.w);
            int tpos; bool smp = row >= MP; int sb = 0;
            if (!smp) tpos = row & (SEQ - 1); else { tpos = (row - MP) & 7; sb = (row - MP) >> 3; }
#pragma unroll
            for (int e = 0; e < 8; ++e) { g1[e] = 0.f; g2[e] = 0.f; }
            if (tpos >= 1) { const u32x4 w = *(const u32x4*)(GG + (size_t)(row - 1) * DFF + ch0);
                g1[0] = bflo(w.x); g1[1] = bfhi(w.x); g1[2] = bflo(w.y); g1[3] = bfhi(w.y); g1[4] = bflo(w.z); g1[5] = bfhi(w.z); g1[6] = bflo(w.w); g1[7] = bfhi(w.w); }
            else if (smp) { const float* sp = state_conv + ((size_t)sb * 2 + 1) * DFF + ch0;
#pragma unroll
                for (int e = 0; e < 8; ++e) g1[e] = sp[e]; }
            if (tpos >= 2) { const u32x4 w = *(const u32x4*)(GG + (size_t)(row - 2) * DFF + ch0);
                g2[0] = bflo(w.x); g2[1] = bfhi(w.x); g2[2] = bflo(w.y); g2[3] = bfhi(w.y); g2[4] = bflo(w.z); g2[5] = bfhi(w.z); g2[6] = bflo(w.w); g2[7] = bfhi(w.w); }
            else if (smp) { const float* sp = state_conv + ((size_t)sb * 2 + tpos) * DFF + ch0;
#pragma unroll
                for (int e = 0; e < 8; ++e) g2[e] = sp[e]; }
            float a[8];
#pragma unroll
            for (int e = 0; e < 8; ++e) { const int ch = ch0 + e;
                const float gc = conv_b[ch] + conv_w[ch] * g2[e] + conv_w[DFF + ch] * g1[e] + conv_w[2 * DFF + ch] * g0[e];
                const float z = 0.7978845608028654f * (gc + 0.044715f * gc * gc * gc);
                const float ge = gc * frcp(1.f + fexp2(-2.f * LOG2E * z));
                a[e] = ge * uu[e]; }
            u32x4 w; w.x = pk2(a[0], a[1]); w.y = pk2(a[2], a[3]); w.z = pk2(a[4], a[5]); w.w = pk2(a[6], a[7]);
            *(u32x4*)(ACT + (size_t)row * DFF + ch0) = w;
        }
    }
    xcd_barrier(bar); PHASE_ARGS();

    {
        pg8::Gemm g{ACT, Wdt, DFF, DFF, DFF}; pg8::StaticOrder S; S.init(MT, 1024, G, bx);
        pg8::Epi6 E{X1, X2};
        pg8::gemm_phase<pg8::Epi6, pg8::StaticOrder>(lds, g, S, E, tid);
    }
    xcd_barrier(bar); PHASE_ARGS();

    for (int m = gw; m < MT; m += NGW) {
        const f32x4* xr = (const f32x4*)(X2 + (size_t)m * D) + lane; const f32x4* gr = (const f32x4*)final_g + lane;
        f32x4 v[4]; float s = 0.f;
#pragma unroll
        for (int j = 0; j < 4; ++j) { v[j] = xr[64 * j]; s += (v[j][0] * v[j][0] + v[j][1] * v[j][1]) + (v[j][2] * v[j][2] + v[j][3] * v[j][3]); }
        const float rstd = frsq(wave_sum(s) * (1.f / 1024.f) + EPS);
        f32x4* o = (f32x4*)(out + (m < MP ? O_YP + (size_t)m * D : O_YS + (size_t)(m - MP) * D)) + lane;
#pragma unroll
        for (int j = 0; j < 4; ++j) o[64 * j] = v[j] * rstd * gr[64 * j];
    }
}

#undef ws
#undef out
extern "C" void kernel_launch(void* const* d_in, const int* in_sizes, int n_in, void* d_out, int out_size, void* d_ws, size_t ws_size, hipStream_t stream) {
    static int grid = 0;
    if (grid == 0) {
        if (n_in != 33 || (size_t)out_size != O_END || ws_size < WS_END) { fprintf(stderr, "kernel_launch: unexpected shapes (n_in %d, out %d, ws %zu)\n", n_in, out_size, ws_size); grid = -1; return; }
        int dev = 0, cus = 0;
        if (hipGetDevice(&dev) != hipSuccess || hipDeviceGetAttribute(&cus, hipDeviceAttributeMultiprocessorCount, dev) != hipSuccess) { grid = -1; return; }
        if (hipFuncSetAttribute((const void*)fwd_kernel, hipFuncAttributeMaxDynamicSharedMemorySize, LDS_BYTES) != hipSuccess) { fprintf(stderr, "kernel_launch: hipFuncSetAttribute failed\n"); grid = -1; return; }
        int per_cu = 0;
        if (hipOccupancyMaxActiveBlocksPerMultiprocessor(&per_cu, (const void*)fwd_kernel, NTHR, LDS_BYTES) != hipSuccess || per_cu < 1) fprintf(stderr, "kernel_launch: occupancy query reports %d\n", per_cu);
        (void)hipGetLastError();
        grid = cus;
    }
    if (grid < 0) return;
    if (hipMemsetAsync((char*)d_ws + WS_CTL, 0, CTL_ZERO_BYTES, stream) != hipSuccess) return;
    Args a{};
    for (int i = 0; i < 33; ++i) a.in[i] = d_in[i];
    a.out = (float*)d_out; a.ws = (unsigned char*)d_ws;
    hipLaunchKernelGGL(fwd_kernel, dim3(grid), dim3(NTHR), LDS_BYTES, stream, a);
}
```

Before: 1.383 ms.

## Fuse branch-merge GEMMs via K-hooks, split-K decoder down-proj, rework conv-GELU loop

The three branch-projection GEMMs (with the fp32 TMP round trip between them) become one K=1024 GEMM. Mid-K hooks rescale the accumulators by the ratio of successive gate values, so each branch still gets its own gate, and the last gate is applied in the epilogue. The down-projection for the 1024 sample rows is split along K into 11 chunks that write fp32 partials; the final RMSNorm sums these with X1, aimed at better load balance for the small M. The causal conv-GELU loop now handles 8 consecutive rows per thread, reusing prior-row values and loading weights once. The bf16 pack becomes a builtin conversion. The costs are extra partial-buffer traffic, added reciprocal precision error from the gate-ratio trick (clamped at 1e-20), and more code complexity.

```diff
diff --git a/kernel.hip b/kernel.hip
--- a/kernel.hip
+++ b/kernel.hip
@@ -28,7 +28,8 @@
 constexpr size_t WS_SS = 491 * MiB, WS_GG = 493 * MiB, WS_UU = 587 * MiB, WS_ACT = 681 * MiB, WS_X2 = 775 * MiB, WS_END = 843 * MiB;
 constexpr int CW_BAR = 4096;
 
-__device__ __forceinline__ unsigned pk2(float lo, float hi) { unsigned r; asm("v_cvt_pk_bf16_f32 %0, %1, %2" : "=v"(r) : "v"(lo), "v"(hi)); return r; }
+typedef __bf16 bf16x2_t __attribute__((ext_vector_type(2)));
+__device__ __forceinline__ unsigned pk2(float lo, float hi) { const f32x2 v = {lo, hi}; const bf16x2_t b = __builtin_convertvector(v, bf16x2_t); return __builtin_bit_cast(unsigned, b); }
 __device__ __forceinline__ float bflo(unsigned w) { return __builtin_bit_cast(float, w << 16); }
 __device__ __forceinline__ float bfhi(unsigned w) { return __builtin_bit_cast(float, w & 0xffff0000u); }
 template <int CTRL> __device__ __forceinline__ float dppx(float v) { return __builtin_bit_cast(float, __builtin_amdgcn_update_dpp(0, __builtin_bit_cast(int, v), CTRL, 0xf, 0xf, true)); }
@@ -54,7 +55,7 @@
 __host__ __device__ __forceinline__ void stage_rc(int b, int& R, int& C) { const int st = b / 1024, sb = b % 1024, swz = sb ^ (((sb >> 9) & 1) << 5); R = (st >> 1) * 16 + swz / 64; C = (st & 1) * 32 + (swz % 64) / 2; }
 __host__ __device__ __forceinline__ int perm32(int rho) { const int n = rho >> 4, i = rho & 15; return 8 * (i >> 2) + 4 * n + (i & 3); }
 
-struct Unit { int pm, pn; };
+struct Unit { int pm, pn, ko; };
 struct Gemm { const bf16* A; const bf16* Bt; int K, lda, ldb; };
 
 struct StaticOrder {
@@ -64,7 +65,7 @@
         const long L = (long)i * G + c; if (L >= nwg) return false;
         int wgid = (int)L; { const int q = nwg / NXCD, r = nwg % NXCD, xcd = wgid % NXCD, off = wgid / NXCD; wgid = (xcd < r ? xcd * (q + 1) : r * (q + 1) + (xcd - r) * q) + off; }
         const int nig = WGM * nN, gid = wgid / nig, fm = gid * WGM, gsz = (nM - fm) < WGM ? (nM - fm) : WGM;
-        u.pm = fm + ((wgid % nig) % gsz); u.pn = (wgid % nig) / gsz; return true;
+        u.pm = fm + ((wgid % nig) % gsz); u.pn = (wgid % nig) / gsz; u.ko = 0; return true;
     }
     __device__ __forceinline__ void a_ready(const Unit&) const {}
     __device__ __forceinline__ void done(const Unit&) const {}
@@ -76,8 +77,16 @@
         const long L = (long)i * G + c;
         if (L < so.nwg) return so.next(i, u);
         const int e = (int)(L - so.nwg); if (e >= 16) return false;
-        u.pm = 68 + (e >> 1); u.pn = 20 + (e & 1); return true;
-    }
+        u.pm = 68 + (e >> 1); u.pn = 20 + (e & 1); u.ko = 0; return true;
+    }
+    __device__ __forceinline__ void a_ready(const Unit&) const {}
+    __device__ __forceinline__ void done(const Unit&) const {}
+};
+
+struct SplitOrder {
+    int G, c, nitems, KC;
+    __device__ void init(int nchunks, int KC_, int G_, int c_) { G = G_; c = c_; nitems = 16 * nchunks; KC = KC_; }
+    __device__ bool next(int i, Unit& u) const { const long L = (long)i * G + c; if (L >= nitems) return false; const int j = (int)L & 15; u.pm = 64 + (j >> 2); u.pn = j & 3; u.ko = ((int)L >> 4) * KC; return true; }
     __device__ __forceinline__ void a_ready(const Unit&) const {}
     __device__ __forceinline__ void done(const Unit&) const {}
 };
@@ -119,7 +128,7 @@
 #pragma unroll
                 for (int n = 0; n < 2; ++n) acc[a][b][m][n] = (f32x4){0.f, 0.f, 0.f, 0.f};
     bf16x8 At[4][2], B0[2][2], B1[2][2];
-    const char* cA = (const char*)g.A + (size_t)cur.pm * tstepA; const char* cB = (const char*)g.Bt + (size_t)cur.pn * tstepB;
+    const char* cA = (const char*)g.A + (size_t)cur.pm * tstepA + (size_t)cur.ko * 2; const char* cB = (const char*)g.Bt + (size_t)cur.pn * tstepB + (size_t)cur.ko * 2;
     S.a_ready(cur);
     PG8_STAGE(PG8_SB(0, 0), cB, voffB); PG8_STAGE(PG8_SB(0, 1), cB + hstepB, voffB); PG8_STAGE(PG8_SA(0, 0), cA, voffA); PG8_STAGE(PG8_SA(0, 1), cA + hstepA, voffA);
     if (wr == 1) PG8_BAR;
@@ -128,13 +137,14 @@
     PG8_WAIT_V(6); PG8_BAR;
     for (;;) {
         const bool has_next = S.next(ui + 1, nxt);
-        const char* nA = has_next ? (const char*)g.A + (size_t)nxt.pm * tstepA : cA; const char* nB = has_next ? (const char*)g.Bt + (size_t)nxt.pn * tstepB : cB;
+        const char* nA = has_next ? (const char*)g.A + (size_t)nxt.pm * tstepA + (size_t)nxt.ko * 2 : cA; const char* nB = has_next ? (const char*)g.Bt + (size_t)nxt.pn * tstepB + (size_t)nxt.ko * 2 : cB;
         for (int t = 0; t < nt; t += 2) {
             const bool last = (t == nt - 2);
             const char* a1 = cA + (size_t)(t + 1) * kstep;
             const char* a2 = last ? nA : cA + (size_t)(t + 2) * kstep; const char* b2 = last ? nB : cB + (size_t)(t + 2) * kstep;
             const char* a3 = a2 + kstep; const char* b3 = b2 + kstep;
             if (last && has_next) S.a_ready(nxt);
+            if constexpr (Epi::KHOOK) { if (t == Epi::KH0 || t == Epi::KH1) E.khook(acc, cur, t, wr, wc, fr, fq); }
             PG8_LDB(B0, 0, 0); PG8_LDB(B1, 0, 1); PG8_SCHED; PG8_LDA(At, 0, 0); PG8_STAGE(PG8_SA(1, 1), a1 + hstepA, voffA);
             PG8_WAIT_V(8); PG8_WAIT_L(0); PG8_BAR; PG8_MMA(0, 0, At, B0); PG8_MMA(0, 1, At, B1); PG8_BAR; PG8_SCHED;
             PG8_LDA(At, 0, 1); PG8_STAGE(PG8_SB(0, 0), b2, voffB); PG8_STAGE(PG8_SB(0, 1), b2 + hstepB, voffB); PG8_STAGE(PG8_SA(0, 0), a2, voffA);
@@ -175,7 +185,7 @@
 typedef f32x4 Acc[2][2][4][2];
 
 struct Epi1 {
-    static constexpr bool PERM = true;
+    static constexpr bool PERM = true, KHOOK = false;
     bf16 *Qb, *Kb, *Vb, *QMb, *G, *MKb, *MVb; float* U; float* out;
     __device__ __forceinline__ void operator()(const Acc& acc, const Unit& u, int wr, int wc, int fr, int fq) const {
         asm volatile("" : "+v"(fr), "+v"(fq));
@@ -210,9 +220,28 @@
     }
 };
 
-template <int MODE> struct Epi3 {
-    static constexpr bool PERM = true;
-    const bf16* G; float* TMP; bf16* MG;
+struct Epi3 {
+    static constexpr bool PERM = true, KHOOK = true; static constexpr int KH0 = 8, KH1 = 12;
+    const bf16* G; bf16* MG;
+    __device__ __forceinline__ void khook(Acc& acc, const Unit& u, int t, int wr, int wc, int fr, int fq) const {
+        asm volatile("" : "+v"(fr), "+v"(fq));
+        const size_t row0 = (size_t)u.pm * 256; const int col0 = u.pn * 256 + wc * 32 + 8 * fq + (t == KH0 ? 0 : 1024);
+#pragma unroll
+        for (int ai = 0; ai < 2; ++ai)
+#pragma unroll
+            for (int m = 0; m < 4; ++m) { const size_t r = row0 + (size_t)(128 * ai + 64 * wr + 16 * m + fr);
+#pragma unroll
+                for (int bj = 0; bj < 2; ++bj) { const bf16* gp = G + r * 3072 + col0 + 128 * bj;
+                    const u32x4 nu = *(const u32x4*)gp, de = *(const u32x4*)(gp + 1024);
+                    float rt[8];
+                    rt[0] = bflo(nu.x) * frcp(fmaxf(bflo(de.x), 1e-20f)); rt[1] = bfhi(nu.x) * frcp(fmaxf(bfhi(de.x), 1e-20f));
+                    rt[2] = bflo(nu.y) * frcp(fmaxf(bflo(de.y), 1e-20f)); rt[3] = bfhi(nu.y) * frcp(fmaxf(bfhi(de.y), 1e-20f));
+                    rt[4] = bflo(nu.z) * frcp(fmaxf(bflo(de.z), 1e-20f)); rt[5] = bfhi(nu.z) * frcp(fmaxf(bfhi(de.z), 1e-20f));
+                    rt[6] = bflo(nu.w) * frcp(fmaxf(bflo(de.w), 1e-20f)); rt[7] = bfhi(nu.w) * frcp(fmaxf(bfhi(de.w), 1e-20f));
+#pragma unroll
+                    for (int j = 0; j < 4; ++j) { acc[ai][bj][m][0][j] *= rt[j]; acc[ai][bj][m][1][j] *= rt[4 + j]; } }
+                asm volatile("" ::: "memory"); }
+    }
     __device__ __forceinline__ void operator()(const Acc& acc, const Unit& u, int wr, int wc, int fr, int fq) const {
         asm volatile("" : "+v"(fr), "+v"(fq));
         const size_t row0 = (size_t)u.pm * 256; const int col0 = u.pn * 256 + wc * 32 + 8 * fq;
@@ -222,20 +251,17 @@
             for (int m = 0; m < 4; ++m) { const size_t r = row0 + (size_t)(128 * ai + 64 * wr + 16 * m + fr);
 #pragma unroll
                 for (int bj = 0; bj < 2; ++bj) { const int c = col0 + 128 * bj;
-                    const u32x4 gw = *(const u32x4*)(G + r * 3072 + c);
+                    const u32x4 gw = *(const u32x4*)(G + r * 3072 + 2048 + c);
                     f32x4 a0 = acc[ai][bj][m][0], a1 = acc[ai][bj][m][1];
-                    a0[0] *= bflo(gw.x); a0[1] *= bfhi(gw.x); a0[2] *= bflo(gw.y); a0[3] *= bfhi(gw.y);
-                    a1[0] *= bflo(gw.z); a1[1] *= bfhi(gw.z); a1[2] *= bflo(gw.w); a1[3] *= bfhi(gw.w);
-                    float* tp = TMP + r * 1024 + c;
-                    if (MODE >= 1) { a0 = a0 + *(const f32x4*)tp; a1 = a1 + *(const f32x4*)(tp + 4); }
-                    if (MODE <= 1) { *(f32x4*)tp = a0; *(f32x4*)(tp + 4) = a1; }
-                    else { u32x4 w; w.x = pk2(a0[0], a0[1]); w.y = pk2(a0[2], a0[3]); w.z = pk2(a1[0], a1[1]); w.w = pk2(a1[2], a1[3]); *(u32x4*)(MG + r * 1024 + c) = w; } }
+                    a0[0] *= fmaxf(bflo(gw.x), 1e-20f); a0[1] *= fmaxf(bfhi(gw.x), 1e-20f); a0[2] *= fmaxf(bflo(gw.y), 1e-20f); a0[3] *= fmaxf(bfhi(gw.y), 1e-20f);
+                    a1[0] *= fmaxf(bflo(gw.z), 1e-20f); a1[1] *= fmaxf(bfhi(gw.z), 1e-20f); a1[2] *= fmaxf(bflo(gw.w), 1e-20f); a1[3] *= fmaxf(bfhi(gw.w), 1e-20f);
+                    u32x4 w; w.x = pk2(a0[0], a0[1]); w.y = pk2(a0[2], a0[3]); w.z = pk2(a1[0], a1[1]); w.w = pk2(a1[2], a1[3]); *(u32x4*)(MG + r * 1024 + c) = w; }
                 asm volatile("" ::: "memory"); }
     }
 };
 
 struct Epi4 {
-    static constexpr bool PERM = true;
+    static constexpr bool PERM = true, KHOOK = false;
     const float *xp, *xs, *g2; float* X1; bf16* A2; float* SS;
     __device__ __forceinline__ void operator()(const Acc& acc, const Unit& u, int wr, int wc, int fr, int fq) const {
         asm volatile("" : "+v"(fr), "+v"(fq));
@@ -267,7 +293,7 @@
 };
 
 struct Epi5 {
-    static constexpr bool PERM = true;
+    static constexpr bool PERM = true, KHOOK = false;
     const float* SS; bf16 *GG, *UU; float* out;
     __device__ __forceinline__ void operator()(const Acc& acc, const Unit& u, int wr, int wc, int fr, int fq) const {
         asm volatile("" : "+v"(fr), "+v"(fq));
@@ -292,7 +318,7 @@
 };
 
 struct Epi6 {
-    static constexpr bool PERM = true;
+    static constexpr bool PERM = true, KHOOK = false;
     const float* X1; float* X2;
     __device__ __forceinline__ void operator()(const Acc& acc, const Unit& u, int wr, int wc, int fr, int fq) const {
         asm volatile("" : "+v"(fr), "+v"(fq));
@@ -306,6 +332,20 @@
                     const f32x4 v0 = *(const f32x4*)(X1 + o) + acc[ai][bj][m][0], v1 = *(const f32x4*)(X1 + o + 4) + acc[ai][bj][m][1];
                     *(f32x4*)(X2 + o) = v0; *(f32x4*)(X2 + o + 4) = v1; }
                 asm volatile("" ::: "memory"); }
+    }
+};
+struct EpiPart {
+    static constexpr bool PERM = true, KHOOK = false;
+    float* PART; int KC;
+    __device__ __forceinline__ void operator()(const Acc& acc, const Unit& u, int wr, int wc, int fr, int fq) const {
+        asm volatile("" : "+v"(fr), "+v"(fq));
+        float* base = PART + ((size_t)(u.ko / KC) * MS + (size_t)(u.pm - 64) * 256) * 1024 + u.pn * 256 + wc * 32 + 8 * fq;
+#pragma unroll
+        for (int ai = 0; ai < 2; ++ai)
+#pragma unroll
+            for (int m = 0; m < 4; ++m) { float* rp = base + (size_t)(128 * ai + 64 * wr + 16 * m + fr) * 1024;
+#pragma unroll
+                for (int bj = 0; bj < 2; ++bj) { *(f32x4*)(rp + 128 * bj) = acc[ai][bj][m][0]; *(f32x4*)(rp + 128 * bj + 4) = acc[ai][bj][m][1]; } }
     }
 };
 }
@@ -702,6 +742,7 @@
 #define UU ((bf16*)(ws + WS_UU))
 #define ACT ((bf16*)(ws + WS_ACT))
 #define X2 ((float*)(ws + WS_X2))
+#define PART ((float*)(ws + WS_TMP))
 typedef const __attribute__((address_space(4))) unsigned long long* KAP;
 #define KA(i) ((void*)ka_l[i])
 #define ws ((unsigned char*)KA(34))
@@ -857,10 +898,9 @@
     xcd_barrier(bar); PHASE_ARGS();
 
     {
-        pg8::StaticOrder S; S.init(MT, 1024, G, bx);
-        { pg8::Gemm g{BR, Wbrt, 512, 1024, 1024}; pg8::Epi3<0> E{Gt, TMP, MG}; pg8::gemm_phase<pg8::Epi3<0>, pg8::StaticOrder>(lds, g, S, E, tid); }
-        { pg8::Gemm g{BR + 512, Wbrt + 512, 256, 1024, 1024}; pg8::Epi3<1> E{Gt + 1024, TMP, MG}; pg8::gemm_phase<pg8::Epi3<1>, pg8::StaticOrder>(lds, g, S, E, tid); }
-        { pg8::Gemm g{BR + 768, Wbrt + 768, 256, 1024, 1024}; pg8::Epi3<2> E{Gt + 2048, TMP, MG}; pg8::gemm_phase<pg8::Epi3<2>, pg8::StaticOrder>(lds, g, S, E, tid); }
+        pg8::Gemm g{BR, Wbrt, 1024, 1024, 1024}; pg8::StaticOrder S; S.init(MT, 1024, G, bx);
+        pg8::Epi3 E{Gt, MG};
+        pg8::gemm_phase<pg8::Epi3, pg8::StaticOrder>(lds, g, S, E, tid);
     }
     xcd_barrier(bar); PHASE_ARGS();
 
@@ -880,43 +920,51 @@
 
     {
         constexpr int CPR = DFF / 8;
-        for (long idx = (long)bx * NTHR + tid; idx < (long)MT * CPR; idx += (long)G * NTHR) {
-            const int row = (int)(idx / CPR), ch0 = (int)(idx % CPR) * 8;
-            const u32x4 g0w = *(const u32x4*)(GG + (size_t)row * DFF + ch0), uw = *(const u32x4*)(UU + (size_t)row * DFF + ch0);
-            float g0[8], g1[8], g2[8], uu[8];
-            g0[0] = bflo(g0w.x); g0[1] = bfhi(g0w.x); g0[2] = bflo(g0w.y); g0[3] = bfhi(g0w.y); g0[4] = bflo(g0w.z); g0[5] = bfhi(g0w.z); g0[6] = bflo(g0w.w); g0[7] = bfhi(g0w.w);
-            uu[0] = bflo(uw.x); uu[1] = bfhi(uw.x); uu[2] = bflo(uw.y); uu[3] = bfhi(uw.y); uu[4] = bflo(uw.z); uu[5] = bfhi(uw.z); uu[6] = bflo(uw.w); uu[7] = bfhi(uw.w);
-            int tpos; bool smp = row >= MP; int sb = 0;
-            if (!smp) tpos = row & (SEQ - 1); else { tpos = (row - MP) & 7; sb = (row - MP) >> 3; }
-#pragma unroll
-            for (int e = 0; e < 8; ++e) { g1[e] = 0.f; g2[e] = 0.f; }
-            if (tpos >= 1) { const u32x4 w = *(const u32x4*)(GG + (size_t)(row - 1) * DFF + ch0);
-                g1[0] = bflo(w.x); g1[1] = bfhi(w.x); g1[2] = bflo(w.y); g1[3] = bfhi(w.y); g1[4] = bflo(w.z); g1[5] = bfhi(w.z); g1[6] = bflo(w.w); g1[7] = bfhi(w.w); }
-            else if (smp) { const float* sp = state_conv + ((size_t)sb * 2 + 1) * DFF + ch0;
-#pragma unroll
-                for (int e = 0; e < 8; ++e) g1[e] = sp[e]; }
-            if (tpos >= 2) { const u32x4 w = *(const u32x4*)(GG + (size_t)(row - 2) * DFF + ch0);
-                g2[0] = bflo(w.x); g2[1] = bfhi(w.x); g2[2] = bflo(w.y); g2[3] = bfhi(w.y); g2[4] = bflo(w.z); g2[5] = bfhi(w.z); g2[6] = bflo(w.w); g2[7] = bfhi(w.w); }
-            else if (smp) { const float* sp = state_conv + ((size_t)sb * 2 + tpos) * DFF + ch0;
-#pragma unroll
-                for (int e = 0; e < 8; ++e) g2[e] = sp[e]; }
-            float a[8];
-#pragma unroll
-            for (int e = 0; e < 8; ++e) { const int ch = ch0 + e;
-                const float gc = conv_b[ch] + conv_w[ch] * g2[e] + conv_w[DFF + ch] * g1[e] + conv_w[2 * DFF + ch] * g0[e];
-                const float z = 0.7978845608028654f * (gc + 0.044715f * gc * gc * gc);
-                const float ge = gc * frcp(1.f + fexp2(-2.f * LOG2E * z));
-                a[e] = ge * uu[e]; }
-            u32x4 w; w.x = pk2(a[0], a[1]); w.y = pk2(a[2], a[3]); w.z = pk2(a[4], a[5]); w.w = pk2(a[6], a[7]);
-            *(u32x4*)(ACT + (size_t)row * DFF + ch0) = w;
-        }
+#define UNPK8(dst, V_) do { const u32x4 t_ = (V_); dst[0] = bflo(t_.x); dst[1] = bfhi(t_.x); dst[2] = bflo(t_.y); dst[3] = bfhi(t_.y); dst[4] = bflo(t_.z); dst[5] = bfhi(t_.z); dst[6] = bflo(t_.w); dst[7] = bfhi(t_.w); } while (0)
+        for (int idx = bx * NTHR + tid; idx < (MT / 8) * CPR; idx += G * NTHR) {
+            const int rb = idx / CPR, ch0 = (idx - rb * CPR) * 8, row0 = rb * 8;
+            float cw0[8], cw1[8], cw2[8], cb[8], gm1[8], gm2[8];
+#pragma unroll
+            for (int e = 0; e < 8; e += 4) { const f32x4 a0 = *(const f32x4*)(conv_w + ch0 + e), a1 = *(const f32x4*)(conv_w + DFF + ch0 + e), a2 = *(const f32x4*)(conv_w + 2 * DFF + ch0 + e), a3 = *(const f32x4*)(conv_b + ch0 + e);
+#pragma unroll
+                for (int j = 0; j < 4; ++j) { cw0[e + j] = a0[j]; cw1[e + j] = a1[j]; cw2[e + j] = a2[j]; cb[e + j] = a3[j]; } }
+            if (row0 < MP) {
+                if ((row0 & (SEQ - 1)) != 0) { const u32x4 w1 = *(const u32x4*)(GG + (size_t)(row0 - 1) * DFF + ch0), w2 = *(const u32x4*)(GG + (size_t)(row0 - 2) * DFF + ch0); UNPK8(gm1, w1); UNPK8(gm2, w2); }
+                else {
+#pragma unroll
+                    for (int e = 0; e < 8; ++e) { gm1[e] = 0.f; gm2[e] = 0.f; } }
+            } else { const float* sp = state_conv + (size_t)((row0 - MP) >> 3) * 2 * DFF + ch0;
+#pragma unroll
+                for (int e = 0; e < 8; e += 4) { const f32x4 s0 = *(const f32x4*)(sp + e), s1 = *(const f32x4*)(sp + DFF + e);
+#pragma unroll
+                    for (int j = 0; j < 4; ++j) { gm2[e + j] = s0[j]; gm1[e + j] = s1[j]; } } }
+            u32x4 gw[8], uw[8];
+#pragma unroll
+            for (int r = 0; r < 8; ++r) { gw[r] = *(const u32x4*)(GG + (size_t)(row0 + r) * DFF + ch0); uw[r] = *(const u32x4*)(UU + (size_t)(row0 + r) * DFF + ch0); }
+#pragma unroll
+            for (int r = 0; r < 8; ++r) {
+                float g0[8], uu[8], a[8]; UNPK8(g0, gw[r]); UNPK8(uu, uw[r]);
+#pragma unroll
+                for (int e = 0; e < 8; ++e) {
+                    const float gc = cb[e] + cw0[e] * gm2[e] + cw1[e] * gm1[e] + cw2[e] * g0[e];
+                    const float z = 0.7978845608028654f * (gc + 0.044715f * gc * gc * gc);
+                    a[e] = gc * frcp(1.f + fexp2(-2.f * LOG2E * z)) * uu[e];
+                    gm2[e] = gm1[e]; gm1[e] = g0[e]; }
+                u32x4 w; w.x = pk2(a[0], a[1]); w.y = pk2(a[2], a[3]); w.z = pk2(a[4], a[5]); w.w = pk2(a[6], a[7]);
+                *(u32x4*)(ACT + (size_t)(row0 + r) * DFF + ch0) = w;
+            }
+        }
+#undef UNPK8
     }
     xcd_barrier(bar); PHASE_ARGS();
 
     {
-        pg8::Gemm g{ACT, Wdt, DFF, DFF, DFF}; pg8::StaticOrder S; S.init(MT, 1024, G, bx);
-        pg8::Epi6 E{X1, X2};
-        pg8::gemm_phase<pg8::Epi6, pg8::StaticOrder>(lds, g, S, E, tid);
+        { pg8::Gemm g{ACT, Wdt, DFF, DFF, DFF}; pg8::StaticOrder S; S.init(MP, 1024, G, bx);
+          pg8::Epi6 E{X1, X2};
+          pg8::gemm_phase<pg8::Epi6, pg8::StaticOrder>(lds, g, S, E, tid); }
+        { pg8::Gemm g{ACT, Wdt, 256, DFF, DFF}; pg8::SplitOrder S; S.init(DFF / 256, 256, G, bx);
+          pg8::EpiPart E{PART, 256};
+          pg8::gemm_phase<pg8::EpiPart, pg8::SplitOrder>(lds, g, S, E, tid); }
     }
     xcd_barrier(bar); PHASE_ARGS();
 
@@ -924,7 +972,20 @@
         const f32x4* xr = (const f32x4*)(X2 + (size_t)m * D) + lane; const f32x4* gr = (const f32x4*)final_g + lane;
         f32x4 v[4]; float s = 0.f;
 #pragma unroll
-        for (int j = 0; j < 4; ++j) { v[j] = xr[64 * j]; s += (v[j][0] * v[j][0] + v[j][1] * v[j][1]) + (v[j][2] * v[j][2] + v[j][3] * v[j][3]); }
+        for (int j = 0; j < 4; ++j) v[j] = (f32x4){0.f, 0.f, 0.f, 0.f};
+        if (m < MP) {
+#pragma unroll
+            for (int j = 0; j < 4; ++j) v[j] = xr[64 * j];
+        } else {
+            const f32x4* x1r = (const f32x4*)(X1 + (size_t)m * D) + lane;
+#pragma unroll
+            for (int j = 0; j < 4; ++j) v[j] = x1r[64 * j];
+            for (int ch = 0; ch < DFF / 256; ++ch) { const f32x4* pr = (const f32x4*)(PART + ((size_t)ch * MS + (size_t)(m - MP)) * D) + lane;
+#pragma unroll
+                for (int j = 0; j < 4; ++j) v[j] = v[j] + pr[64 * j]; }
+        }
+#pragma unroll
+        for (int j = 0; j < 4; ++j) s += (v[j][0] * v[j][0] + v[j][1] * v[j][1]) + (v[j][2] * v[j][2] + v[j][3] * v[j][3]);
         const float rstd = frsq(wave_sum(s) * (1.f / 1024.f) + EPS);
         f32x4* o = (f32x4*)(out + (m < MP ? O_YP + (size_t)m * D : O_YS + (size_t)(m - MP) * D)) + lane;
 #pragma unroll
```

New measurement: 1.270 ms. -8.2%, faster.
